# Optimization experiments

Measured on AMD Instinct MI355X. Metric: run time of the kernel, lower is better.

The kernel has to match this reference:

```python
"""Two-layer hybrid decoder trunk in the parallel head-group (Hymba-style) pattern.

16 learned meta tokens are prepended to x (BATCH, SEQ, D_MODEL); every layer then does
  x = x + RMSNorm_post( W_out [ mLSTM_heads(u) ; MLA_heads(u) ] ),  u = RMSNorm_pre(x)
  x = x + RMSNorm_post( SwiGLU( RMSNorm_pre(x) ) )
where [mLSTM ; MLA] both read columns of ONE combined input projection u @ w_in.
The meta positions are dropped at the end: output (BATCH, SEQ, D_MODEL).
"""
import jax, jax.numpy as jnp
from jax import lax

D_MODEL = 4096
BATCH = 1
SEQ = 16384
DEPTH = 2

N_META = 16
MIX_W = D_MODEL
M_HEADS = 4
M_W = MIX_W // 2
M_V = M_W // M_HEADS
M_QK = M_V // 2
M_CHUNK = 64
CONV_W = 4
A_HEADS = 16
A_W = MIX_W - M_W
A_V = A_W // A_HEADS
NOPE = 128
ROPE = 64
Q_LORA = 1536
KV_LORA = 512
Q_BLOCK = 128
ROPE_THETA = 10000.0
NORM_EPS = 1e-6
D_FF = -(-8 * D_MODEL // (3 * 256)) * 256
IN_SIZES = (M_HEADS * M_QK, M_HEADS * M_QK, M_W, M_W, M_HEADS, M_HEADS, Q_LORA, KV_LORA, ROPE)
N_IN = sum(IN_SIZES)
NEG_SCORE = -1e30


def rmsnorm(x, g):
    xf = x.astype(jnp.float32)
    y = xf * lax.rsqrt(jnp.mean(xf * xf, axis=-1, keepdims=True) + NORM_EPS)
    return (y * g.astype(jnp.float32)).astype(x.dtype)


def split_cols(z):
    idx, acc = [], 0
    for s in IN_SIZES[:-1]:
        acc += s
        idx.append(acc)
    return jnp.split(z, idx, axis=-1)


def apply_rope(x, cos, sin):
    half = x.shape[-1] // 2
    x1 = x[..., :half].astype(jnp.float32)
    x2 = x[..., half:].astype(jnp.float32)
    return jnp.concatenate([x1 * cos - x2 * sin, x1 * sin + x2 * cos], axis=-1).astype(x.dtype)


def causal_dwconv(x, w):
    k_w, c = w.shape
    return lax.conv_general_dilated(x, w[:, None, :].astype(x.dtype), window_strides=(1,),
                                    padding=((k_w - 1, 0),), dimension_numbers=('NWC', 'WIO', 'NWC'),
                                    feature_group_count=c)


def mlstm_chunkwise(q, k, v, log_i, log_f):
    B, H, Lp, dk = q.shape
    dv = v.shape[-1]
    nc = Lp // M_CHUNK

    def chunks(t):
        return jnp.moveaxis(t.reshape(B, H, nc, M_CHUNK, *t.shape[3:]), 2, 0)

    tril = jnp.tril(jnp.ones((M_CHUNK, M_CHUNK), dtype=bool))

    def step(carry, xs):
        C, n, m = carry
        qc, kc, vc, li, lf = xs
        qf = qc.astype(jnp.float32)
        kf = kc.astype(jnp.float32)
        vf = vc.astype(jnp.float32)
        b = jnp.cumsum(lf, axis=-1)
        g = b[..., -1]
        d = jnp.where(tril, b[..., :, None] - b[..., None, :] + li[..., None, :], -jnp.inf)
        inter = b + m[..., None]
        m_t = jnp.maximum(inter, jnp.max(d, axis=-1))
        w_inter = jnp.exp(inter - m_t)
        s = jnp.einsum('bhtd,bhsd->bhts', qf, kf) * jnp.exp(d - m_t[..., None])
        num = w_inter[..., None] * jnp.einsum('bhtd,bhde->bhte', qf, C) + jnp.einsum('bhts,bhse->bhte', s, vf)
        den = w_inter * jnp.einsum('bhtd,bhd->bht', qf, n) + jnp.sum(s, axis=-1)
        h = num / jnp.maximum(jnp.abs(den), jnp.exp(-m_t))[..., None]
        a = g[..., None] - b + li
        m_new = jnp.maximum(g + m, jnp.max(a, axis=-1))
        decay = jnp.exp(g + m - m_new)
        wk = kf * jnp.exp(a - m_new[..., None])[..., None]
        C_new = decay[..., None, None] * C + jnp.einsum('bhsd,bhse->bhde', wk, vf)
        n_new = decay[..., None] * n + jnp.sum(wk, axis=2)
        return (C_new, n_new, m_new), h

    init = (jnp.zeros((B, H, dk, dv), jnp.float32), jnp.zeros((B, H, dk), jnp.float32),
            jnp.zeros((B, H), jnp.float32))
    xs = (chunks(q), chunks(k), chunks(v), chunks(log_i), chunks(log_f))
    _, h = lax.scan(step, init, xs)
    return jnp.moveaxis(h, 0, 2).reshape(B, H, Lp, dv)


def mlstm_group(q_in, k_in, v_in, o_pre, i_pre, f_pre, conv_w, b_gates, g_mnorm):
    B, L, _ = v_in.shape
    qk = jax.nn.silu(causal_dwconv(jnp.concatenate([q_in, k_in], axis=-1), conv_w))
    q, k = jnp.split(qk, 2, axis=-1)
    pad = (-L) % M_CHUNK

    def heads(t, dim):
        t = t.reshape(B, L, M_HEADS, dim).transpose(0, 2, 1, 3)
        return jnp.pad(t, ((0, 0), (0, 0), (pad, 0), (0, 0)))

    def gate_pad(t, fill):
        return jnp.pad(jnp.transpose(t, (0, 2, 1)), ((0, 0), (0, 0), (pad, 0)), constant_values=fill)

    log_i = gate_pad(i_pre.astype(jnp.float32) + b_gates[:M_HEADS].astype(jnp.float32), -jnp.inf)
    log_f = gate_pad(jax.nn.log_sigmoid(f_pre.astype(jnp.float32) + b_gates[M_HEADS:].astype(jnp.float32)), 0.0)
    h = mlstm_chunkwise(heads(q, M_QK) * (M_QK ** -0.5), heads(k, M_QK), heads(v_in, M_V), log_i, log_f)
    h = h[:, :, pad:].transpose(0, 2, 1, 3)
    h = rmsnorm(h, g_mnorm.reshape(M_HEADS, M_V))
    return (jax.nn.sigmoid(o_pre.astype(jnp.float32)) * h.reshape(B, L, M_W)).astype(v_in.dtype)


def mla_group(c_q, c_kv, k_rope, g_cq, w_uq, g_ckv, w_ukv, cos, sin):
    B, L, _ = c_q.shape
    q = (rmsnorm(c_q, g_cq) @ w_uq).reshape(B, L, A_HEADS, NOPE + ROPE)
    q = jnp.concatenate([q[..., :NOPE], apply_rope(q[..., NOPE:], cos[:, None, :], sin[:, None, :])], axis=-1)
    kv = (rmsnorm(c_kv, g_ckv) @ w_ukv).reshape(B, L, A_HEADS, NOPE + A_V)
    kr = apply_rope(k_rope, cos, sin)
    k = jnp.concatenate([kv[..., :NOPE], jnp.broadcast_to(kr[:, :, None, :], (B, L, A_HEADS, ROPE))], axis=-1)
    v = kv[..., NOPE:]
    pad = (-L) % Q_BLOCK
    Lp = L + pad
    nb = Lp // Q_BLOCK

    def prep(t):
        return jnp.pad(t, ((0, 0), (pad, 0), (0, 0), (0, 0))).transpose(0, 2, 1, 3)

    q, k, v = prep(q), prep(k), prep(v)
    q_blocks = jnp.moveaxis(q.reshape(B, A_HEADS, nb, Q_BLOCK, NOPE + ROPE), 2, 0)
    key_pos = jnp.arange(Lp)
    key_ok = key_pos >= pad
    scale = (NOPE + ROPE) ** -0.5

    def attend(args):
        qb, start = args
        s = jnp.einsum('bhqd,bhkd->bhqk', qb, k, preferred_element_type=jnp.float32) * scale
        q_pos = start + jnp.arange(Q_BLOCK)
        mask = (key_pos[None, :] <= q_pos[:, None]) & key_ok[None, :]
        p = jax.nn.softmax(jnp.where(mask, s, NEG_SCORE), axis=-1)
        return jnp.einsum('bhqk,bhkd->bhqd', p.astype(v.dtype), v)

    o = lax.map(attend, (q_blocks, jnp.arange(nb) * Q_BLOCK))
    o = jnp.moveaxis(o, 0, 2).reshape(B, A_HEADS, Lp, A_V)[:, :, pad:]
    return o.transpose(0, 2, 1, 3).reshape(B, L, A_W)


def hybrid_layer(x, cos, sin, g_mix_pre, w_in, conv_w, b_gates, g_mnorm, g_cq, w_uq, g_ckv, w_ukv,
                 w_out, g_mix_post, g_ffn_pre, w_gu, w_down, g_ffn_post):
    u = rmsnorm(x, g_mix_pre)
    mq, mk, mv, mo, mi, mf, cq, ckv, kr = split_cols(u @ w_in)
    h_m = mlstm_group(mq, mk, mv, mo, mi, mf, conv_w, b_gates, g_mnorm)
    h_a = mla_group(cq, ckv, kr, g_cq, w_uq, g_ckv, w_ukv, cos, sin)
    mix = jnp.concatenate([h_m, h_a.astype(h_m.dtype)], axis=-1) @ w_out
    x = x + rmsnorm(mix, g_mix_post)
    gate, up = jnp.split(rmsnorm(x, g_ffn_pre) @ w_gu, 2, axis=-1)
    y = (jax.nn.silu(gate) * up) @ w_down
    return x + rmsnorm(y, g_ffn_post)


def setup_inputs(seed: int = 0) -> dict:
    key = jax.random.key(seed)
    ks = jax.random.split(key, 20)
    f32 = jnp.float32

    def nrm(k, shape, scale):
        return jax.random.normal(k, shape, f32) * scale

    def gain(k, shape):
        return 1.0 + 0.05 * jax.random.normal(k, shape, f32)

    f_bias = jnp.linspace(3.0, 6.0, M_HEADS, dtype=f32)[None, :] + 0.1 * jax.random.normal(ks[8], (DEPTH, M_HEADS), f32)
    i_bias = 0.1 * jax.random.normal(ks[9], (DEPTH, M_HEADS), f32)
    return {
        'x': nrm(ks[0], (BATCH, SEQ, D_MODEL), 1.0),
        'meta': nrm(ks[1], (N_META, D_MODEL), 1.0),
        'g_mix_pre': gain(ks[2], (DEPTH, D_MODEL)),
        'w_in': nrm(ks[3], (DEPTH, D_MODEL, N_IN), D_MODEL ** -0.5),
        'conv_w': nrm(ks[4], (DEPTH, CONV_W, 2 * M_HEADS * M_QK), CONV_W ** -0.5),
        'b_gates': jnp.concatenate([i_bias, f_bias], axis=-1),
        'g_mnorm': gain(ks[5], (DEPTH, M_W)),
        'g_cq': gain(ks[6], (DEPTH, Q_LORA)),
        'w_uq': nrm(ks[7], (DEPTH, Q_LORA, A_HEADS * (NOPE + ROPE)), Q_LORA ** -0.5),
        'g_ckv': gain(ks[10], (DEPTH, KV_LORA)),
        'w_ukv': nrm(ks[11], (DEPTH, KV_LORA, A_HEADS * (NOPE + A_V)), KV_LORA ** -0.5),
        'w_out': nrm(ks[12], (DEPTH, MIX_W, D_MODEL), MIX_W ** -0.5),
        'g_mix_post': gain(ks[13], (DEPTH, D_MODEL)),
        'g_ffn_pre': gain(ks[14], (DEPTH, D_MODEL)),
        'w_gu': nrm(ks[15], (DEPTH, D_MODEL, 2 * D_FF), D_MODEL ** -0.5),
        'w_down': nrm(ks[16], (DEPTH, D_FF, D_MODEL), D_FF ** -0.5),
        'g_ffn_post': gain(ks[17], (DEPTH, D_MODEL)),
    }


def reference(x, meta, g_mix_pre, w_in, conv_w, b_gates, g_mnorm, g_cq, w_uq, g_ckv, w_ukv,
              w_out, g_mix_post, g_ffn_pre, w_gu, w_down, g_ffn_post):
    B = x.shape[0]
    h = jnp.concatenate([jnp.broadcast_to(meta[None].astype(x.dtype), (B, N_META, D_MODEL)), x], axis=1)
    L = h.shape[1]
    pos = jnp.arange(L, dtype=jnp.float32)
    inv_freq = ROPE_THETA ** (-jnp.arange(ROPE // 2, dtype=jnp.float32) / (ROPE // 2))
    ang = pos[:, None] * inv_freq[None, :]
    cos, sin = jnp.cos(ang), jnp.sin(ang)
    for l in range(DEPTH):
        h = hybrid_layer(h, cos, sin, g_mix_pre[l], w_in[l], conv_w[l], b_gates[l], g_mnorm[l], g_cq[l],
                         w_uq[l], g_ckv[l], w_ukv[l], w_out[l], g_mix_post[l], g_ffn_pre[l], w_gu[l],
                         w_down[l], g_ffn_post[l])
    return h[:, N_META:]
```

## Files before the change

### kernel.hip

```cpp
#include <hip/hip_runtime.h>
#include <cstdio>
#include <cstdint>

#ifndef MK_PER_PHASE
#define MK_PER_PHASE 0
#endif

#define LAS __attribute__((address_space(3)))
typedef unsigned short bf16_t;
typedef short bf16x8 __attribute__((ext_vector_type(8)));
typedef short s16x4 __attribute__((ext_vector_type(4)));
typedef float f32x4 __attribute__((ext_vector_type(4)));
typedef float f32x16 __attribute__((ext_vector_type(16)));
typedef unsigned u32x4 __attribute__((ext_vector_type(4)));
typedef unsigned u32x2 __attribute__((ext_vector_type(2)));

constexpr int DM = 4096, SEQ = 16384, NMETA = 16;
constexpr int RFIRST = 240;
constexpr int R = 16640;
constexpr int NIN = 8448;
constexpr int ZQ = 0, ZK = 1024, ZV = 2048, ZO = 4096, ZCQ = 6144, ZCKV = 7680, ZKR = 8192, ZGI = 8256, ZGF = 8260;
constexpr int NIN_SRC = 8264;
constexpr int QL = 1536, KVL = 512, NQF = 3072, NKVF = 4096;
constexpr int DFF = 11008, NGU = 22016;
constexpr float EPS = 1e-6f;
constexpr int NCHUNK = R / 64;
constexpr int NQB = R / 256;

constexpr size_t MiB = 1u << 20;
constexpr size_t WS_CTL = 0, CTL_BYTES = 1 * MiB;
constexpr size_t WS_COS = 2 * MiB, WS_SIN = 5 * MiB;
constexpr size_t WS_LI = 8 * MiB, WS_LF = 9 * MiB;
constexpr size_t SZ_WIN = (size_t)NIN * DM * 2, SZ_WUQ = (size_t)NQF * QL * 2, SZ_WUKV = (size_t)NKVF * KVL * 2,
                 SZ_WOUT = (size_t)DM * DM * 2, SZ_WGU = (size_t)NGU * DM * 2, SZ_WDN = (size_t)DM * DFF * 2;
constexpr size_t SZ_WL = SZ_WIN + SZ_WUQ + SZ_WUKV + SZ_WOUT + SZ_WGU + SZ_WDN;
constexpr size_t WS_W = 16 * MiB;
constexpr size_t WS_HRES = WS_W + 2 * SZ_WL;
constexpr size_t WS_U = WS_HRES + (size_t)R * DM * 4;
constexpr size_t WS_Z = WS_U + (size_t)R * DM * 2;
constexpr size_t WS_QC = WS_Z + (size_t)R * NIN * 2;
constexpr size_t WS_KC = WS_QC + (size_t)R * 1024 * 2;
constexpr size_t WS_CQN = WS_KC + (size_t)R * 1024 * 2;
constexpr size_t WS_CKVN = WS_CQN + (size_t)R * QL * 2;
constexpr size_t WS_KRR = WS_CKVN + (size_t)R * KVL * 2;
constexpr size_t WS_QF = WS_KRR + (size_t)R * 64 * 2;
constexpr size_t WS_KVF = WS_QF + (size_t)R * NQF * 2;
constexpr size_t WS_HM = WS_KVF + (size_t)R * NKVF * 2;
constexpr size_t WS_HCAT = WS_HM + (size_t)R * 2048 * 4;
constexpr size_t WS_CST = WS_HCAT + (size_t)R * DM * 2;
constexpr size_t WS_NST = WS_CST + (size_t)3 * 16 * 512 * 64 * 4;
constexpr size_t WS_END = WS_NST + (size_t)3 * 16 * 256 * 4;
static_assert((size_t)R * DFF * 2 <= WS_CKVN - WS_Z, "act overlay fits in z|qc|kc|cqn");
constexpr int CW_BAR = 4096;
constexpr int CW_Q = 16384;
constexpr int CW_P1 = 32768;

__device__ __forceinline__ float bf2f(unsigned short b) { return __uint_as_float(((unsigned)b) << 16); }
__device__ __forceinline__ float bflo(unsigned w) { return __uint_as_float(w << 16); }
__device__ __forceinline__ float bfhi(unsigned w) { return __uint_as_float(w & 0xffff0000u); }
__device__ __forceinline__ unsigned cvt_pk_bf16(float lo, float hi) { unsigned r; asm volatile("v_cvt_pk_bf16_f32 %0, %1, %2" : "=v"(r) : "v"(lo), "v"(hi)); return r; }
__device__ __forceinline__ unsigned short f2bf(float f) { return (unsigned short)(cvt_pk_bf16(f, 0.f) & 0xffffu); }
__device__ __forceinline__ float wave_sum(float v) {
#pragma unroll
    for (int o = 1; o < 64; o <<= 1) v += __shfl_xor(v, o);
    return v;
}
__device__ __forceinline__ float fexp(float x) { return __builtin_amdgcn_exp2f(x * 1.4426950408889634f); }
__device__ __forceinline__ int opaque(int x) { asm volatile("" : "+v"(x)); return x; }
#define LDS_WAIT() asm volatile("s_waitcnt lgkmcnt(0)" ::: "memory")
#define SBAR() __builtin_amdgcn_sched_barrier(0)

#define XB_TMO      128
#define XB_XCNT(j)  (256  + 64 * (j))
#define XB_XSUB(j)  (1280 + 64 * (j))
#define XB_XGEN(j)  (2304 + 64 * (j))
#define XB_TOP      3328
#define XB_TOPGEN   3392
#define XCD_BAR_WORDS 3456
#define XB_SPIN_CAP (1u << 20)

__device__ __forceinline__ unsigned xb_ld(unsigned* p)              { return __hip_atomic_load(p, __ATOMIC_RELAXED, __HIP_MEMORY_SCOPE_AGENT); }
__device__ __forceinline__ unsigned xb_add(unsigned* p, unsigned v) { return __hip_atomic_fetch_add(p, v, __ATOMIC_RELAXED, __HIP_MEMORY_SCOPE_AGENT); }
__device__ __forceinline__ unsigned xb_xcc_id() { return (unsigned)__builtin_amdgcn_s_getreg((3 << 11) | 20) & 0xFu; }
#define XB_SPIN(cond, bar) do { unsigned _sp = 0; while (cond) { __builtin_amdgcn_s_sleep(1); \
    if ((++_sp & 255u) == 0u) { if (xb_ld(&(bar)[XB_TMO])) break; if (_sp > XB_SPIN_CAP) { atomicAdd(&(bar)[XB_TMO], 1u); break; } } } } while (0)

struct XcdBarrier { unsigned* bar; unsigned x; volatile LAS unsigned* st; };

__device__ __forceinline__ XcdBarrier xcd_barrier_post(unsigned* bar, volatile LAS unsigned* st) {
    XcdBarrier b; b.bar = bar; b.x = xb_xcc_id(); b.st = st;
    if (threadIdx.x == 0) (void)xb_add(&bar[XB_XCNT(b.x)], 1u);
    return b;
}
__device__ __forceinline__ void xcd_barrier_complete(unsigned* bar, unsigned x, unsigned& nloc, unsigned& nx) {
    const unsigned G = gridDim.x * gridDim.y * gridDim.z;
    unsigned sum, cnt, mine, sp = 0u;
    for (;;) {
        sum = 0u; cnt = 0u; mine = 0u;
#pragma unroll
        for (unsigned j = 0; j < 16; ++j) { const unsigned c = xb_ld(&bar[XB_XCNT(j)]); sum += c; cnt += (c > 0u) ? 1u : 0u; mine = (j == x) ? c : mine; }
        if (sum == G) break;
        __builtin_amdgcn_s_sleep(1);
        if ((++sp & 255u) == 0u) { if (xb_ld(&bar[XB_TMO])) break; if (sp > XB_SPIN_CAP) { atomicAdd(&bar[XB_TMO], 1u); break; } }
    }
    nloc = mine > 0u ? mine : 1u; nx = cnt > 0u ? cnt : 1u;
}
__device__ __forceinline__ void xcd_barrier(const XcdBarrier& b) {
    asm volatile("s_waitcnt vmcnt(0)" ::: "memory");
    __syncthreads();
    if (threadIdx.x == 0) {
        unsigned* bar = b.bar;
        __builtin_amdgcn_s_waitcnt(0);
        unsigned nloc = b.st[0], nx = b.st[1];
        if (nloc == 0u) { xcd_barrier_complete(bar, b.x, nloc, nx); b.st[0] = nloc; b.st[1] = nx; }
        const unsigned old = xb_add(&bar[XB_XSUB(b.x)], 1u);
        const unsigned gen = old / nloc;
        if (old + 1u == (gen + 1u) * nloc) {
            __builtin_amdgcn_fence(__ATOMIC_RELEASE, "agent");
            asm volatile("s_waitcnt vmcnt(0)" ::: "memory");
            const unsigned og = xb_add(&bar[XB_TOP], 1u);
            const unsigned tg = og / nx;
            if (og + 1u == (tg + 1u) * nx) xb_add(&bar[XB_TOPGEN], 1u);
            else XB_SPIN(xb_ld(&bar[XB_TOPGEN]) == tg, bar);
            __builtin_amdgcn_fence(__ATOMIC_ACQUIRE, "agent");
            xb_add(&bar[XB_XGEN(b.x)], 1u);
            asm volatile("s_waitcnt vmcnt(0)" ::: "memory");
        } else {
            XB_SPIN(xb_ld(&bar[XB_XGEN(b.x)]) == gen, bar);
            __builtin_amdgcn_fence(__ATOMIC_ACQUIRE, "agent");
            asm volatile("s_waitcnt vmcnt(0)" ::: "memory");
        }
    }
    __syncthreads();
}

namespace pg8 {
constexpr int BM = 256, BK = 64, HALF = 128, HTB = HALF * BK * 2, STAGE_BYTES = 8 * HTB, NXCD = 8, WGM = 8;
__device__ __forceinline__ int lds_byte(int r, int c) { const int st = (r >> 4) * 2 + (c >> 5), rr = r & 15, cc = c & 31, ob = rr * 64 + cc * 2; return st * 1024 + (ob ^ (((ob >> 9) & 1) << 5)); }
__device__ __forceinline__ void stage_rc(int b, int& R_, int& C) { const int st = b / 1024, sb = b % 1024, swz = sb ^ (((sb >> 9) & 1) << 5); R_ = (st >> 1) * 16 + swz / 64; C = (st & 1) * 32 + (swz % 64) / 2; }
__device__ __forceinline__ int perm32(int rho) { const int n = rho >> 4, i = rho & 15; return 8 * (i >> 2) + 4 * n + (i & 3); }
struct Unit { int pm, pn; };
struct Gemm { const bf16_t* A; const bf16_t* Bt; int M, N, K, lda, ldb; };
struct StaticOrder {
    int nM, nN, nwg, G, c;
    __device__ void init(int M, int N, int G_, int c_) { nM = M / BM; nN = N / BM; nwg = nM * nN; G = G_; c = c_; }
    __device__ bool next(int i, Unit& u) const {
        const long L = (long)i * G + c; if (L >= nwg) return false;
        int wgid = (int)L; { const int q = nwg / NXCD, r = nwg % NXCD, xcd = wgid % NXCD, off = wgid / NXCD; wgid = (xcd < r ? xcd * (q + 1) : r * (q + 1) + (xcd - r) * q) + off; }
        const int nig = WGM * nN, gid = wgid / nig, fm = gid * WGM, gsz = (nM - fm) < WGM ? (nM - fm) : WGM;
        u.pm = fm + ((wgid % nig) % gsz); u.pn = (wgid % nig) / gsz; return true;
    }
};
struct EpiBf16 {
    static constexpr bool PERM = true;
    bf16_t* O; int ldc;
    __device__ __forceinline__ void operator()(const f32x4 (&acc)[2][2][4][2], const Unit& u, int wr, int wc, int fr, int fq) const {
        const int row0 = u.pm * BM + wr * 64 + fr, col0 = u.pn * BM + wc * 32 + 8 * fq;
#pragma unroll
        for (int ai = 0; ai < 2; ++ai)
#pragma unroll
            for (int m = 0; m < 4; ++m) { bf16_t* rowp = O + (size_t)(row0 + ai * HALF + m * 16) * ldc + col0;
#pragma unroll
                for (int bj = 0; bj < 2; ++bj) { const f32x4 v0 = acc[ai][bj][m][0], v1 = acc[ai][bj][m][1];
                    u32x4 w; w.x = cvt_pk_bf16(v0[0], v0[1]); w.y = cvt_pk_bf16(v0[2], v0[3]); w.z = cvt_pk_bf16(v1[0], v1[1]); w.w = cvt_pk_bf16(v1[2], v1[3]);
                    *(u32x4*)(rowp + bj * HALF) = w; } }
    }
};
__device__ __forceinline__ float silu_mul(float g, float u) { return g * u * __builtin_amdgcn_rcpf(1.0f + __builtin_amdgcn_exp2f(-g * 1.4426950408889634f)); }
struct EpiSwiGLU {
    static constexpr bool PERM = true;
    bf16_t* O; int ldc;
    __device__ __forceinline__ void operator()(const f32x4 (&acc)[2][2][4][2], const Unit& u, int wr, int wc, int fr, int fq) const {
        const int row0 = u.pm * BM + wr * 64 + fr, col0 = u.pn * HALF + wc * 32 + 8 * fq;
#pragma unroll
        for (int ai = 0; ai < 2; ++ai)
#pragma unroll
            for (int m = 0; m < 4; ++m) { bf16_t* rowp = O + (size_t)(row0 + ai * HALF + m * 16) * ldc + col0;
                const f32x4 g0 = acc[ai][0][m][0], g1 = acc[ai][0][m][1], u0 = acc[ai][1][m][0], u1 = acc[ai][1][m][1];
                u32x4 w; w.x = cvt_pk_bf16(silu_mul(g0[0], u0[0]), silu_mul(g0[1], u0[1])); w.y = cvt_pk_bf16(silu_mul(g0[2], u0[2]), silu_mul(g0[3], u0[3]));
                w.z = cvt_pk_bf16(silu_mul(g1[0], u1[0]), silu_mul(g1[1], u1[1])); w.w = cvt_pk_bf16(silu_mul(g1[2], u1[2]), silu_mul(g1[3], u1[3]));
                *(u32x4*)rowp = w; }
    }
};

template <class Epi>
__device__ __forceinline__ void gemm_phase(LAS unsigned char* lds, const Gemm g, const StaticOrder& S, const Epi& E) {
    const int tid = opaque(threadIdx.x), wid = __builtin_amdgcn_readfirstlane(tid >> 6), lane = tid & 63, wr = wid >> 2, wc = wid & 3, fr = lane & 15, fq = lane >> 4;
    const int K = g.K, nt = K / BK;
    unsigned voffA[2], voffB[2];
#pragma unroll
    for (int i = 0; i < 2; ++i) { int R_, C; stage_rc(tid * 16 + i * 8192, R_, C); const int Rb = Epi::PERM ? ((R_ & ~31) + perm32(R_ & 31)) : R_;
        voffA[i] = (unsigned)(R_ * g.lda + C) * 2u; voffB[i] = (unsigned)(Rb * g.ldb + C) * 2u; }
    const size_t kstep = (size_t)(BK * 2);
    const size_t hstepA = (size_t)HALF * g.lda * 2, hstepB = (size_t)HALF * g.ldb * 2;
    const size_t tstepA = 2 * hstepA, tstepB = 2 * hstepB;
    const unsigned ldsw = (unsigned)wid * 1024u;
    const int aoff = lds_byte(wr * 64 + fr, fq * 8), boff = lds_byte(wc * 32 + fr, fq * 8);
#define PG8_SA(b, h) (((b) * 2 + (h)) * HTB)
#define PG8_SB(b, h) ((4 + (b) * 2 + (h)) * HTB)
#define PG8_STAGE(bufoff, gbase, voff) do { _Pragma("unroll") for (int _i = 0; _i < 2; ++_i) \
        __builtin_amdgcn_global_load_lds((const unsigned*)((const char*)(gbase) + (voff)[_i]), (LAS unsigned*)(lds + (bufoff) + ldsw + _i * 8192), 16, 0, 0); } while (0)
#define PG8_LDA(dst, b, h) do { _Pragma("unroll") for (int m = 0; m < 4; ++m) _Pragma("unroll") for (int k = 0; k < 2; ++k) dst[m][k] = *(const LAS bf16x8*)(lds + PG8_SA(b, h) + aoff + m * 2048 + k * 1024); } while (0)
#define PG8_LDB(dst, b, h) do { _Pragma("unroll") for (int n = 0; n < 2; ++n) _Pragma("unroll") for (int k = 0; k < 2; ++k) dst[n][k] = *(const LAS bf16x8*)(lds + PG8_SB(b, h) + boff + n * 2048 + k * 1024); } while (0)
#define PG8_MMA(ai, bj, At, Bt) do { __builtin_amdgcn_s_setprio(1); _Pragma("unroll") for (int m = 0; m < 4; ++m) _Pragma("unroll") for (int n = 0; n < 2; ++n) _Pragma("unroll") for (int k = 0; k < 2; ++k) \
        acc[ai][bj][m][n] = __builtin_amdgcn_mfma_f32_16x16x32_bf16(Bt[n][k], At[m][k], acc[ai][bj][m][n], 0, 0, 0); __builtin_amdgcn_s_setprio(0); } while (0)
#define PG8_WAIT_V(n) asm volatile("s_waitcnt vmcnt(" #n ")" ::: "memory")
#define PG8_WAIT_L(n) asm volatile("s_waitcnt lgkmcnt(" #n ")" ::: "memory")
#define PG8_BAR __builtin_amdgcn_s_barrier()
#define PG8_SCHED __builtin_amdgcn_sched_barrier(0)
    Unit cur, nxt; int ui = 0;
    if (!S.next(0, cur)) return;
    f32x4 acc[2][2][4][2];
#pragma unroll
    for (int a = 0; a < 2; ++a)
#pragma unroll
        for (int b = 0; b < 2; ++b)
#pragma unroll
            for (int m = 0; m < 4; ++m)
#pragma unroll
                for (int n = 0; n < 2; ++n) acc[a][b][m][n] = (f32x4){0.f, 0.f, 0.f, 0.f};
    bf16x8 At[4][2], B0[2][2], B1[2][2];
    const char* cA = (const char*)g.A + (size_t)cur.pm * tstepA; const char* cB = (const char*)g.Bt + (size_t)cur.pn * tstepB;
    PG8_STAGE(PG8_SB(0, 0), cB, voffB); PG8_STAGE(PG8_SA(0, 0), cA, voffA); PG8_STAGE(PG8_SB(0, 1), cB + hstepB, voffB); PG8_STAGE(PG8_SA(0, 1), cA + hstepA, voffA);
    if (wr == 1) PG8_BAR;
    PG8_WAIT_V(4); PG8_BAR;
    PG8_STAGE(PG8_SB(1, 0), cB + kstep, voffB); PG8_STAGE(PG8_SA(1, 0), cA + kstep, voffA); PG8_STAGE(PG8_SB(1, 1), cB + hstepB + kstep, voffB);
    PG8_WAIT_V(6); PG8_BAR;
    for (;;) {
        const bool has_next = S.next(ui + 1, nxt);
        const char* nA = has_next ? (const char*)g.A + (size_t)nxt.pm * tstepA : cA; const char* nB = has_next ? (const char*)g.Bt + (size_t)nxt.pn * tstepB : cB;
        for (int t = 0; t < nt; t += 2) {
            const bool last = (t == nt - 2);
            const char* a1 = cA + (size_t)(t + 1) * kstep;
            const char* a2 = last ? nA : cA + (size_t)(t + 2) * kstep; const char* b2 = last ? nB : cB + (size_t)(t + 2) * kstep;
            const char* a3 = a2 + kstep; const char* b3 = b2 + kstep;
            PG8_LDB(B0, 0, 0); PG8_SCHED; PG8_LDA(At, 0, 0); PG8_STAGE(PG8_SA(1, 1), a1 + hstepA, voffA);
            PG8_WAIT_L(8); PG8_BAR; PG8_WAIT_L(0); PG8_MMA(0, 0, At, B0); PG8_BAR; PG8_SCHED;
            PG8_LDB(B1, 0, 1); PG8_STAGE(PG8_SB(0, 0), b2, voffB);
            PG8_BAR; PG8_WAIT_L(0); PG8_MMA(0, 1, At, B1); PG8_BAR;
            PG8_LDA(At, 0, 1); PG8_STAGE(PG8_SA(0, 0), a2, voffA);
            PG8_BAR; PG8_WAIT_L(0); PG8_MMA(1, 0, At, B0); PG8_BAR; PG8_SCHED;
            PG8_STAGE(PG8_SB(0, 1), b2 + hstepB, voffB);
            PG8_WAIT_V(6); PG8_BAR; PG8_MMA(1, 1, At, B1); PG8_BAR;
            PG8_LDB(B0, 1, 0); PG8_SCHED; PG8_LDA(At, 1, 0); PG8_STAGE(PG8_SA(0, 1), a2 + hstepA, voffA);
            PG8_WAIT_L(8); PG8_BAR; PG8_WAIT_L(0); PG8_MMA(0, 0, At, B0); PG8_BAR; PG8_SCHED;
            PG8_LDB(B1, 1, 1); PG8_STAGE(PG8_SB(1, 0), b3, voffB);
            PG8_BAR; PG8_WAIT_L(0); PG8_MMA(0, 1, At, B1); PG8_BAR;
            PG8_LDA(At, 1, 1); PG8_STAGE(PG8_SA(1, 0), a3, voffA);
            PG8_BAR; PG8_WAIT_L(0); PG8_MMA(1, 0, At, B0); PG8_BAR; PG8_SCHED;
            PG8_STAGE(PG8_SB(1, 1), b3 + hstepB, voffB);
            PG8_WAIT_V(6); PG8_BAR; PG8_MMA(1, 1, At, B1); PG8_BAR;
        }
        E(acc, cur, wr, wc, fr, fq);
        if (!has_next) break;
#pragma unroll
        for (int a = 0; a < 2; ++a)
#pragma unroll
            for (int b = 0; b < 2; ++b)
#pragma unroll
                for (int m = 0; m < 4; ++m)
#pragma unroll
                    for (int n = 0; n < 2; ++n) acc[a][b][m][n] = (f32x4){0.f, 0.f, 0.f, 0.f};
        cur = nxt; cA = nA; cB = nB; ++ui;
    }
    PG8_WAIT_V(0);
    if (wr == 0) PG8_BAR;
    PG8_BAR;
#undef PG8_SA
#undef PG8_SB
#undef PG8_STAGE
#undef PG8_LDA
#undef PG8_LDB
#undef PG8_MMA
#undef PG8_WAIT_V
#undef PG8_WAIT_L
#undef PG8_BAR
#undef PG8_SCHED
}
}


__device__ __forceinline__ void thin_gemm16(LAS unsigned char* lds, const bf16_t* A, int lda, const bf16_t* Bt, int ldb, int K, int N, bf16_t* O, int ldc, int bx, int G) {
    const int tid = opaque(threadIdx.x), wave = __builtin_amdgcn_readfirstlane(tid >> 6), lane = tid & 63, n16 = lane & 15, g = lane >> 4;
    LAS f32x4* red = (LAS f32x4*)lds;
    const int nsteps = K / 32;
    for (int nt = bx; nt < N / 16; nt += G) {
        const bf16_t* ap = A + (size_t)n16 * lda + 8 * g; const bf16_t* bp = Bt + (size_t)(nt * 16 + n16) * ldb + 8 * g;
        f32x4 acc = (f32x4){0.f, 0.f, 0.f, 0.f};
        int ks = wave;
        for (; ks + 24 < nsteps; ks += 32) {
            bf16x8 a0 = *(const bf16x8*)(ap + (size_t)ks * 32), b0 = *(const bf16x8*)(bp + (size_t)ks * 32);
            bf16x8 a1 = *(const bf16x8*)(ap + (size_t)(ks + 8) * 32), b1 = *(const bf16x8*)(bp + (size_t)(ks + 8) * 32);
            bf16x8 a2 = *(const bf16x8*)(ap + (size_t)(ks + 16) * 32), b2 = *(const bf16x8*)(bp + (size_t)(ks + 16) * 32);
            bf16x8 a3 = *(const bf16x8*)(ap + (size_t)(ks + 24) * 32), b3 = *(const bf16x8*)(bp + (size_t)(ks + 24) * 32);
            acc = __builtin_amdgcn_mfma_f32_16x16x32_bf16(a0, b0, acc, 0, 0, 0); acc = __builtin_amdgcn_mfma_f32_16x16x32_bf16(a1, b1, acc, 0, 0, 0);
            acc = __builtin_amdgcn_mfma_f32_16x16x32_bf16(a2, b2, acc, 0, 0, 0); acc = __builtin_amdgcn_mfma_f32_16x16x32_bf16(a3, b3, acc, 0, 0, 0);
        }
        for (; ks < nsteps; ks += 8) { const bf16x8 a0 = *(const bf16x8*)(ap + (size_t)ks * 32), b0 = *(const bf16x8*)(bp + (size_t)ks * 32);
            acc = __builtin_amdgcn_mfma_f32_16x16x32_bf16(a0, b0, acc, 0, 0, 0); }
        red[wave * 64 + lane] = acc;
        __syncthreads();
        if (wave == 0) { f32x4 t = red[lane];
#pragma unroll
            for (int w = 1; w < 8; ++w) t += red[w * 64 + lane];
#pragma unroll
            for (int i = 0; i < 4; ++i) O[(size_t)(4 * g + i) * ldc + nt * 16 + n16] = f2bf(t[i]); }
        __syncthreads();
    }
}

template <int MAP> __device__ __forceinline__ int map_col(int n) {
    if (MAP == 0) return n;
    if (MAP == 1) return n < 6144 ? n : (n < 8256 ? n + 8 : (n < 8264 ? n - 2112 : -1));
    const int T = n >> 8, w = n & 255; return w < 128 ? 128 * T + w : DFF + 128 * T + (w - 128);
}
template <int MAP> __device__ __forceinline__ void cvt_matrix(const float* W, int K, int Nsrc, bf16_t* WT, int Ndst, LAS float* scr, int lane, int gw, int NGW) {
    const int nblk = Ndst / 32, nitems = (K / 64) * nblk;
    for (int item = gw; item < nitems; item += NGW) {
        const int kb = item / nblk, nb = item % nblk, k0 = 64 * kb, n0 = 32 * nb;
        const int src = map_col<MAP>(n0 + (lane & 31));
        const float* wp = W + (size_t)(k0 + (lane >> 5)) * Nsrc + (src >= 0 ? src : 0);
#pragma unroll 8
        for (int i = 0; i < 32; ++i) { const int kk = 2 * i + (lane >> 5); float v = wp[(size_t)(2 * i) * Nsrc]; if (src < 0) v = 0.f; scr[kk * 33 + (lane & 31)] = v; }
        LDS_WAIT();
        const int c = lane & 7;
#pragma unroll
        for (int j = 0; j < 4; ++j) { const int n = (lane >> 3) + 8 * j; const LAS float* s = scr + (8 * c) * 33 + n;
            u32x4 o; o.x = cvt_pk_bf16(s[0 * 33], s[1 * 33]); o.y = cvt_pk_bf16(s[2 * 33], s[3 * 33]); o.z = cvt_pk_bf16(s[4 * 33], s[5 * 33]); o.w = cvt_pk_bf16(s[6 * 33], s[7 * 33]);
            *(u32x4*)(WT + (size_t)(n0 + n) * K + k0 + 8 * c) = o; }
        LDS_WAIT();
    }
}

struct Ptrs {
    const float* in[17]; float* out; unsigned char* ws;
};
__device__ __forceinline__ bf16_t* w_ptr(unsigned char* ws, int l, int which) {
    size_t off = WS_W + (size_t)l * SZ_WL;
    if (which > 0) off += SZ_WIN; if (which > 1) off += SZ_WUQ; if (which > 2) off += SZ_WUKV; if (which > 3) off += SZ_WOUT; if (which > 4) off += SZ_WGU;
    return (bf16_t*)(ws + off);
}

__device__ __forceinline__ void p_prologue(const Ptrs& P, LAS unsigned char* lds, int gw, int NGW, int wave, int lane) {
    lane = opaque(lane); gw = opaque(gw);
    LAS float* scr = (LAS float*)(lds + wave * 8704);
    for (int l = 0; l < 2; ++l) {
        cvt_matrix<1>(P.in[3] + (size_t)l * DM * NIN_SRC, DM, NIN_SRC, w_ptr(P.ws, l, 0), NIN, scr, lane, gw, NGW);
        cvt_matrix<0>(P.in[8] + (size_t)l * QL * NQF, QL, NQF, w_ptr(P.ws, l, 1), NQF, scr, lane, gw, NGW);
        cvt_matrix<0>(P.in[10] + (size_t)l * KVL * NKVF, KVL, NKVF, w_ptr(P.ws, l, 2), NKVF, scr, lane, gw, NGW);
        cvt_matrix<0>(P.in[11] + (size_t)l * DM * DM, DM, DM, w_ptr(P.ws, l, 3), DM, scr, lane, gw, NGW);
        cvt_matrix<2>(P.in[14] + (size_t)l * DM * NGU, DM, NGU, w_ptr(P.ws, l, 4), NGU, scr, lane, gw, NGW);
        cvt_matrix<0>(P.in[15] + (size_t)l * DFF * DM, DFF, DM, w_ptr(P.ws, l, 5), DM, scr, lane, gw, NGW);
    }
    float* cosT = (float*)(P.ws + WS_COS); float* sinT = (float*)(P.ws + WS_SIN);
    for (int idx = gw * 64 + lane; idx < R * 32; idx += NGW * 64) {
        const int r = idx >> 5, i = idx & 31; const int pos = r >= RFIRST ? r - RFIRST : 0;
        const float invf = (float)pow(10000.0, -(double)i / 32.0);
        const float ang = (float)pos * invf;
        cosT[idx] = (float)cos((double)ang); sinT[idx] = (float)sin((double)ang);
    }
    float* hres = (float*)(P.ws + WS_HRES); bf16_t* u = (bf16_t*)(P.ws + WS_U);
    const float* g0 = P.in[2];
    for (int r = gw; r < R; r += NGW) {
        f32x4* hr = (f32x4*)(hres + (size_t)r * DM); u32x2* ur = (u32x2*)(u + (size_t)r * DM);
        if (r < RFIRST) {
#pragma unroll
            for (int j = 0; j < 16; ++j) { hr[64 * j + lane] = (f32x4){0.f, 0.f, 0.f, 0.f}; ur[64 * j + lane] = (u32x2){0u, 0u}; }
            continue;
        }
        const f32x4* src = (const f32x4*)(r < 256 ? P.in[1] + (size_t)(r - RFIRST) * DM : P.in[0] + (size_t)(r - 256) * DM);
        f32x4 v[16]; float ss = 0.f;
#pragma unroll
        for (int j = 0; j < 16; ++j) { v[j] = src[64 * j + lane]; ss += (v[j][0] * v[j][0] + v[j][1] * v[j][1]) + (v[j][2] * v[j][2] + v[j][3] * v[j][3]); }
        const float rs = 1.0f / sqrtf(wave_sum(ss) * (1.0f / DM) + EPS);
#pragma unroll
        for (int j = 0; j < 16; ++j) { hr[64 * j + lane] = v[j]; const f32x4 g = ((const f32x4*)g0)[64 * j + lane];
            ur[64 * j + lane] = (u32x2){cvt_pk_bf16(v[j][0] * rs * g[0], v[j][1] * rs * g[1]), cvt_pk_bf16(v[j][2] * rs * g[2], v[j][3] * rs * g[3])}; }
    }
}

__device__ __forceinline__ void p_resnorm(const bf16_t* y, float* hres, const float* gpost, const float* gnext, bf16_t* u, float* out, int gw, int NGW, int lane) {
    lane = opaque(lane); gw = opaque(gw);
    for (int r = gw; r < R; r += NGW) {
        if (r < RFIRST) continue;
        f32x4* hr = (f32x4*)(hres + (size_t)r * DM); const u32x2* yr = (const u32x2*)(y + (size_t)r * DM);
        f32x4 v[16]; float ss = 0.f;
#pragma unroll
        for (int j = 0; j < 16; ++j) { const u32x2 w = yr[64 * j + lane]; v[j] = (f32x4){bflo(w.x), bfhi(w.x), bflo(w.y), bfhi(w.y)};
            ss += (v[j][0] * v[j][0] + v[j][1] * v[j][1]) + (v[j][2] * v[j][2] + v[j][3] * v[j][3]); }
        const float rs = 1.0f / sqrtf(wave_sum(ss) * (1.0f / DM) + EPS);
        float ss2 = 0.f;
#pragma unroll
        for (int j = 0; j < 16; ++j) { const f32x4 g = ((const f32x4*)gpost)[64 * j + lane]; const f32x4 x = hr[64 * j + lane];
            v[j] = x + v[j] * rs * g; ss2 += (v[j][0] * v[j][0] + v[j][1] * v[j][1]) + (v[j][2] * v[j][2] + v[j][3] * v[j][3]); }
        if (out) {
            if (r >= 256) { f32x4* orow = (f32x4*)(out + (size_t)(r - 256) * DM);
#pragma unroll
                for (int j = 0; j < 16; ++j) orow[64 * j + lane] = v[j]; }
        } else {
            const float rs2 = 1.0f / sqrtf(wave_sum(ss2) * (1.0f / DM) + EPS);
            u32x2* ur = (u32x2*)(u + (size_t)r * DM);
#pragma unroll
            for (int j = 0; j < 16; ++j) { hr[64 * j + lane] = v[j]; const f32x4 g = ((const f32x4*)gnext)[64 * j + lane];
                ur[64 * j + lane] = (u32x2){cvt_pk_bf16(v[j][0] * rs2 * g[0], v[j][1] * rs2 * g[1]), cvt_pk_bf16(v[j][2] * rs2 * g[2], v[j][3] * rs2 * g[3])}; }
        }
    }
}

__device__ __forceinline__ void unpack8(const u32x4 w, float (&f)[8]) {
    f[0] = bflo(w.x); f[1] = bfhi(w.x); f[2] = bflo(w.y); f[3] = bfhi(w.y); f[4] = bflo(w.z); f[5] = bfhi(w.z); f[6] = bflo(w.w); f[7] = bfhi(w.w);
}
__device__ __forceinline__ u32x4 pack8f(const float (&f)[8]) { return (u32x4){cvt_pk_bf16(f[0], f[1]), cvt_pk_bf16(f[2], f[3]), cvt_pk_bf16(f[4], f[5]), cvt_pk_bf16(f[6], f[7])}; }

__device__ __forceinline__ void p_prep(const bf16_t* z, const float* convw, const float* bg, const float* gcq, const float* gckv, const float* cosT, const float* sinT,
                                       bf16_t* qc, bf16_t* kc, float* li, float* lf, bf16_t* cqn, bf16_t* ckvn, bf16_t* krr, int gw, int NGW, int lane) {
    lane = opaque(lane); gw = opaque(gw);
    for (int r = gw; r < R; r += NGW) {
        const bf16_t* zr = z + (size_t)r * NIN;
        if (r < RFIRST) {
            const unsigned zz = (unsigned)opaque(0); const u32x4 zero4 = (u32x4){zz, zz, zz, zz};
#pragma unroll
            for (int j = 0; j < 2; ++j) { *(u32x4*)(qc + (size_t)r * 1024 + 8 * (64 * j + lane)) = zero4; *(u32x4*)(kc + (size_t)r * 1024 + 8 * (64 * j + lane)) = zero4; }
#pragma unroll
            for (int j = 0; j < 3; ++j) *(u32x4*)(cqn + (size_t)r * QL + 8 * (64 * j + lane)) = zero4;
            *(u32x4*)(ckvn + (size_t)r * KVL + 8 * lane) = zero4;
            if (lane < 8) *(u32x4*)(krr + (size_t)r * 64 + 8 * lane) = zero4;
            if (lane < 4) { li[(size_t)r * 4 + lane] = -__builtin_inff(); lf[(size_t)r * 4 + lane] = 0.f; }
            continue;
        }
#pragma unroll
        for (int j = 0; j < 4; ++j) {
            const int c0 = 8 * (64 * j + lane);
            float a[8];
#pragma unroll
            for (int e = 0; e < 8; ++e) a[e] = 0.f;
#pragma unroll
            for (int tap = 0; tap < 4; ++tap) {
                const u32x4 xw = *(const u32x4*)(zr + (ptrdiff_t)(tap - 3) * NIN + c0); float x[8]; unpack8(xw, x);
                const f32x4 w0 = *(const f32x4*)(convw + tap * 2048 + c0), w1 = *(const f32x4*)(convw + tap * 2048 + c0 + 4);
                a[0] += w0[0] * x[0]; a[1] += w0[1] * x[1]; a[2] += w0[2] * x[2]; a[3] += w0[3] * x[3];
                a[4] += w1[0] * x[4]; a[5] += w1[1] * x[5]; a[6] += w1[2] * x[6]; a[7] += w1[3] * x[7];
            }
            const float sc = (c0 < 1024) ? 0.0625f : 1.0f;
#pragma unroll
            for (int e = 0; e < 8; ++e) a[e] = a[e] / (1.0f + __expf(-a[e])) * sc;
            bf16_t* dst = (c0 < 1024) ? qc + (size_t)r * 1024 + c0 : kc + (size_t)r * 1024 + (c0 - 1024);
            *(u32x4*)dst = pack8f(a);
        }
        if (lane < 8) { const float val = bf2f(zr[ZGI + lane]) + bg[lane];
            if (lane < 4) li[(size_t)r * 4 + lane] = val;
            else lf[(size_t)r * 4 + (lane - 4)] = fminf(val, 0.f) - log1pf(__expf(-fabsf(val))); }
        { float x[3][8]; float ss = 0.f;
#pragma unroll
          for (int j = 0; j < 3; ++j) { unpack8(*(const u32x4*)(zr + ZCQ + 8 * (64 * j + lane)), x[j]);
#pragma unroll
              for (int e = 0; e < 8; ++e) ss += x[j][e] * x[j][e]; }
          const float rs = 1.0f / sqrtf(wave_sum(ss) * (1.0f / QL) + EPS);
#pragma unroll
          for (int j = 0; j < 3; ++j) { const int c0 = 8 * (64 * j + lane); const f32x4 g0 = *(const f32x4*)(gcq + c0), g1 = *(const f32x4*)(gcq + c0 + 4);
              float o[8] = {x[j][0] * rs * g0[0], x[j][1] * rs * g0[1], x[j][2] * rs * g0[2], x[j][3] * rs * g0[3], x[j][4] * rs * g1[0], x[j][5] * rs * g1[1], x[j][6] * rs * g1[2], x[j][7] * rs * g1[3]};
              *(u32x4*)(cqn + (size_t)r * QL + c0) = pack8f(o); } }
        { float x[8]; unpack8(*(const u32x4*)(zr + ZCKV + 8 * lane), x); float ss = 0.f;
#pragma unroll
          for (int e = 0; e < 8; ++e) ss += x[e] * x[e];
          const float rs = 1.0f / sqrtf(wave_sum(ss) * (1.0f / KVL) + EPS);
          const f32x4 g0 = *(const f32x4*)(gckv + 8 * lane), g1 = *(const f32x4*)(gckv + 8 * lane + 4);
          float o[8] = {x[0] * rs * g0[0], x[1] * rs * g0[1], x[2] * rs * g0[2], x[3] * rs * g0[3], x[4] * rs * g1[0], x[5] * rs * g1[1], x[6] * rs * g1[2], x[7] * rs * g1[3]};
          *(u32x4*)(ckvn + (size_t)r * KVL + 8 * lane) = pack8f(o); }
        if (lane < 32) { const float x1 = bf2f(zr[ZKR + lane]), x2 = bf2f(zr[ZKR + 32 + lane]); const float c = cosT[(size_t)r * 32 + lane], s = sinT[(size_t)r * 32 + lane];
            krr[(size_t)r * 64 + lane] = f2bf(x1 * c - x2 * s); krr[(size_t)r * 64 + 32 + lane] = f2bf(x1 * s + x2 * c); }
    }
}

__device__ __forceinline__ void p_hcat(const float* hm, const bf16_t* z, const float* gmn, bf16_t* hcat, int gw, int NGW, int lane) {
    lane = opaque(lane); gw = opaque(gw);
    for (int r = gw; r < R; r += NGW) {
        if (r < RFIRST) {
            const unsigned zz = (unsigned)opaque(0); const u32x4 zero4 = (u32x4){zz, zz, zz, zz};
#pragma unroll
            for (int j = 0; j < 8; ++j) *(u32x4*)(hcat + (size_t)r * DM + 8 * (64 * j + lane)) = zero4;
            continue;
        }
#pragma unroll
        for (int h = 0; h < 4; ++h) {
            const int c0 = h * 512 + 8 * lane;
            const f32x4 a = *(const f32x4*)(hm + (size_t)r * 2048 + c0), b = *(const f32x4*)(hm + (size_t)r * 2048 + c0 + 4);
            const float ss = (a[0] * a[0] + a[1] * a[1]) + (a[2] * a[2] + a[3] * a[3]) + (b[0] * b[0] + b[1] * b[1]) + (b[2] * b[2] + b[3] * b[3]);
            const float rs = 1.0f / sqrtf(wave_sum(ss) * (1.0f / 512.0f) + EPS);
            float o[8]; unpack8(*(const u32x4*)(z + (size_t)r * NIN + ZO + c0), o);
            const f32x4 g0 = *(const f32x4*)(gmn + c0), g1 = *(const f32x4*)(gmn + c0 + 4);
            const float hv[8] = {a[0], a[1], a[2], a[3], b[0], b[1], b[2], b[3]}; const float gv[8] = {g0[0], g0[1], g0[2], g0[3], g1[0], g1[1], g1[2], g1[3]};
            float res[8];
#pragma unroll
            for (int e = 0; e < 8; ++e) res[e] = hv[e] * rs * gv[e] / (1.0f + __expf(-o[e]));
            *(u32x4*)(hcat + (size_t)r * DM + c0) = pack8f(res);
        }
    }
}

namespace att {
constexpr float SCALE = 0.07216878364870323f;
constexpr float THR = 8.f;
constexpr int KVBLK = 64, SHM_V = 64 * 128 * 2, SHM_K = 64 * 192 * 2;
constexpr int OFF_V = 0, OFF_K = 2 * SHM_V, OFF_WS = OFF_K + 2 * SHM_K;
__device__ __forceinline__ int v_st(int k, int c) { const int kk = (k & ~0xC) | ((k & 4) << 1) | ((k & 8) >> 1); return ((kk >> 3) * 4 + (c >> 5)) * 512 + ((kk & 7) * 32 + (c & 31)) * 2; }
__device__ __forceinline__ int v_rd_base(int lane) { return ((lane & 3) << 3) | (((lane >> 2) & 3) << 6) | (((lane >> 4) & 1) << 5) | (((lane >> 5) & 1) << 8); }
constexpr int v_rd_off(int d0, int ks, int half) { return d0 * 512 + ks * 4096 + half * 2048; }
__device__ __forceinline__ int crow(int r, int hi) { return (r & 3) + 8 * (r >> 2) + 4 * hi; }
__device__ __forceinline__ int k_off(int row, int ch) { return row * 384 + (((ch & ~7) | ((ch & 7) ^ ((row >> 1) & 7))) << 4); }

__device__ __forceinline__ void partialSM(f32x16& p0, f32x16& p1, float& m_reg, float& mn, float& alpha) {
    float pmax = p0[0];
#pragma unroll
    for (int r = 1; r < 16; ++r) pmax = fmaxf(pmax, p0[r]);
#pragma unroll
    for (int r = 0; r < 16; ++r) pmax = fmaxf(pmax, p1[r]);
    { auto rr = __builtin_amdgcn_permlane32_swap(__float_as_uint(pmax), __float_as_uint(pmax), false, false);
      pmax = fmaxf(__uint_as_float(rr[0]), __uint_as_float(rr[1])); }
    constexpr float C2 = 1.4426950408889634f * SCALE;
    if (__builtin_expect(__all((pmax - m_reg) * SCALE <= THR), 1)) { mn = m_reg; alpha = 1.f; }
    else { mn = fmaxf(m_reg, pmax); alpha = __builtin_amdgcn_exp2f((m_reg - mn) * C2); m_reg = mn; }
    const float mnL = -mn * C2;
#pragma unroll
    for (int r = 0; r < 16; ++r) p0[r] = fmaf(p0[r], C2, mnL);
#pragma unroll
    for (int r = 0; r < 16; ++r) p1[r] = fmaf(p1[r], C2, mnL);
#pragma unroll
    for (int r = 0; r < 16; ++r) p0[r] = __builtin_amdgcn_exp2f(p0[r]);
}
__device__ __forceinline__ void finishSM(f32x16& p0, f32x16& p1, float alpha, float& l_reg, bf16x8& pa0, bf16x8& pa1, bf16x8& pa2, bf16x8& pa3) {
#pragma unroll
    for (int r = 0; r < 16; ++r) p1[r] = __builtin_amdgcn_exp2f(p1[r]);
    float ps = 0;
#pragma unroll
    for (int r = 0; r < 16; ++r) ps += p0[r];
#pragma unroll
    for (int r = 0; r < 16; ++r) ps += p1[r];
    { auto rr = __builtin_amdgcn_permlane32_swap(__float_as_uint(ps), __float_as_uint(ps), false, false);
      ps = __uint_as_float(rr[0]) + __uint_as_float(rr[1]); }
    l_reg = l_reg * alpha + ps;
#define PK4(P, B_, OUT) do { unsigned a0 = cvt_pk_bf16(P[B_+0], P[B_+1]), a1 = cvt_pk_bf16(P[B_+2], P[B_+3]);                          \
        unsigned b0 = cvt_pk_bf16(P[B_+4], P[B_+5]), b1 = cvt_pk_bf16(P[B_+6], P[B_+7]);                                             \
        auto r0 = __builtin_amdgcn_permlane32_swap(a0, b0, false, false); auto r1 = __builtin_amdgcn_permlane32_swap(a1, b1, false, false); \
        u32x4 w = {r0[0], r1[0], r0[1], r1[1]}; OUT = *reinterpret_cast<bf16x8*>(&w); } while (0)
    PK4(p0, 0, pa0); PK4(p0, 8, pa1); PK4(p1, 0, pa2); PK4(p1, 8, pa3);
#undef PK4
}
template <int KB>
__device__ __forceinline__ void qkt(f32x16& p0, f32x16& p1, LAS const char* K_lds, int r32, int hi, const bf16x8* qr) {
    p0 = f32x16{}; p1 = f32x16{};
    LAS const char* kb[4];
#pragma unroll
    for (int dd = 0; dd < 4; ++dd) kb[dd] = K_lds + KB * SHM_K + k_off(r32, dd * 2 + hi);
#pragma unroll
    for (int d0 = 0; d0 < 12; ++d0) { LAS const char* a = kb[d0 & 3] + (d0 >> 2) * 128;
        const bf16x8 b0 = *reinterpret_cast<LAS const bf16x8*>(a);
        const bf16x8 b1 = *reinterpret_cast<LAS const bf16x8*>(a + 32 * 384);
        p0 = __builtin_amdgcn_mfma_f32_32x32x16_bf16(b0, qr[d0], p0, 0, 0, 0);
        p1 = __builtin_amdgcn_mfma_f32_32x32x16_bf16(b1, qr[d0], p1, 0, 0, 0); }
}
template <int VB>
__device__ __forceinline__ void pv_tile(f32x16* o, unsigned vb0, bf16x8 pa0, bf16x8 pa1, bf16x8 pa2, bf16x8 pa3) {
#define TRRD(dst, off) asm volatile("ds_read_b64_tr_b16 %0, %1 offset:%2" : "=&v"(dst) : "v"(vb0), "i"(off) : "memory")
#define PV_D0(d0) do { s16x4 l0, l1, l2, l3, h0, h1, h2, h3; constexpr int b_ = VB * SHM_V + v_rd_off(d0, 0, 0); \
        TRRD(l0, b_); TRRD(h0, b_ + 2048); TRRD(l1, b_ + 4096); TRRD(h1, b_ + 6144); TRRD(l2, b_ + 8192); TRRD(h2, b_ + 10240); TRRD(l3, b_ + 12288); TRRD(h3, b_ + 14336); \
        asm volatile("s_waitcnt lgkmcnt(0)" ::: "memory"); SBAR();   \
        o[d0] = __builtin_amdgcn_mfma_f32_32x32x16_bf16(pa0, (bf16x8){l0[0], l0[1], l0[2], l0[3], h0[0], h0[1], h0[2], h0[3]}, o[d0], 0, 0, 0);   \
        o[d0] = __builtin_amdgcn_mfma_f32_32x32x16_bf16(pa1, (bf16x8){l1[0], l1[1], l1[2], l1[3], h1[0], h1[1], h1[2], h1[3]}, o[d0], 0, 0, 0);   \
        o[d0] = __builtin_amdgcn_mfma_f32_32x32x16_bf16(pa2, (bf16x8){l2[0], l2[1], l2[2], l2[3], h2[0], h2[1], h2[2], h2[3]}, o[d0], 0, 0, 0);   \
        o[d0] = __builtin_amdgcn_mfma_f32_32x32x16_bf16(pa3, (bf16x8){l3[0], l3[1], l3[2], l3[3], h3[0], h3[1], h3[2], h3[3]}, o[d0], 0, 0, 0); } while (0)
    PV_D0(0); PV_D0(1); PV_D0(2); PV_D0(3);
#undef PV_D0
#undef TRRD
}

__device__ __forceinline__ void attn_unit(LAS char* lds, int head, int qb, const bf16_t* qf, const bf16_t* kvf, const bf16_t* krr,
                                          const float* cosT, const float* sinT, bf16_t* hcat) {
    const int tid = opaque(threadIdx.x), wid = __builtin_amdgcn_readfirstlane(tid >> 6), lane = tid & 63, r32 = lane & 31, hi = lane >> 5;
    const int row_w0 = qb * 256 + wid * 32, qrow = row_w0 + r32;
    LAS char* V_lds = lds + OFF_V; LAS char* K_lds = lds + OFF_K;
    LAS float* wsf = (LAS float*)(lds + OFF_WS) + wid * 64; LAS float* li_l = wsf; LAS float* al_l = wsf + 32;
    bf16x8 qr[12];
    { const bf16_t* qp = qf + (size_t)qrow * NQF + head * 192 + hi * 8;
#pragma unroll
      for (int d0 = 0; d0 < 12; ++d0) qr[d0] = *(const bf16x8*)(qp + d0 * 16);
#pragma unroll
      for (int pp = 0; pp < 2; ++pp) {
          const int i0 = pp * 16 + hi * 8;
          const f32x4 c0 = *(const f32x4*)(cosT + (size_t)qrow * 32 + i0), c1 = *(const f32x4*)(cosT + (size_t)qrow * 32 + i0 + 4);
          const f32x4 s0 = *(const f32x4*)(sinT + (size_t)qrow * 32 + i0), s1 = *(const f32x4*)(sinT + (size_t)qrow * 32 + i0 + 4);
          const float cc[8] = {c0[0], c0[1], c0[2], c0[3], c1[0], c1[1], c1[2], c1[3]}, sn[8] = {s0[0], s0[1], s0[2], s0[3], s1[0], s1[1], s1[2], s1[3]};
          float x1[8], x2[8], y1[8], y2[8];
          unpack8(*reinterpret_cast<u32x4*>(&qr[8 + pp]), x1); unpack8(*reinterpret_cast<u32x4*>(&qr[10 + pp]), x2);
#pragma unroll
          for (int e = 0; e < 8; ++e) { y1[e] = x1[e] * cc[e] - x2[e] * sn[e]; y2[e] = x1[e] * sn[e] + x2[e] * cc[e]; }
          u32x4 w1 = pack8f(y1), w2 = pack8f(y2);
          qr[8 + pp] = *reinterpret_cast<bf16x8*>(&w1); qr[10 + pp] = *reinterpret_cast<bf16x8*>(&w2);
      } }
    const int NT = 4 * qb + 1;
    float m_reg = -1e30f, l_reg = 0; f32x16 o[4] = {};
    const int krow = tid >> 3, kc8 = tid & 7;
    const int kwr = krow * 384 + ((kc8 ^ ((krow >> 1) & 7)) << 4);
    const int sr = tid >> 4, sc = (tid & 15) * 8;
    const int vst0 = v_st(sr, sc), vst1 = v_st(32 + sr, sc);
    const unsigned vb0 = (unsigned)(uintptr_t)V_lds + (unsigned)v_rd_base(lane);
    bf16x8 sk[3], sv[2];
#define LOADT(t) do { const int kb_ = (3 + (t)) * KVBLK; const bf16_t* kp_ = kvf + (size_t)(kb_ + krow) * NKVF + head * 256 + kc8 * 8; \
        sk[0] = *(const bf16x8*)kp_; sk[1] = *(const bf16x8*)(kp_ + 64); sk[2] = *(const bf16x8*)(krr + (size_t)(kb_ + krow) * 64 + kc8 * 8); \
        sv[0] = *(const bf16x8*)(kvf + (size_t)(kb_ + sr) * NKVF + head * 256 + 128 + sc); sv[1] = *(const bf16x8*)(kvf + (size_t)(kb_ + 32 + sr) * NKVF + head * 256 + 128 + sc); } while (0)
#define WRITET(bf) do { _Pragma("unroll") for (int i = 0; i < 3; ++i) *(LAS bf16x8*)(K_lds + (bf) * SHM_K + kwr + 128 * i) = sk[i]; \
        *(LAS bf16x8*)(V_lds + (bf) * SHM_V + vst0) = sv[0]; *(LAS bf16x8*)(V_lds + (bf) * SHM_V + vst1) = sv[1]; } while (0)
#define RESC(a) do { if (__any((a) < 1.f)) { if (hi == 0) al_l[r32] = (a); asm volatile("s_waitcnt lgkmcnt(0)" ::: "memory");              \
                     _Pragma("unroll") for (int d_ = 0; d_ < 4; ++d_) _Pragma("unroll") for (int r = 0; r < 16; ++r) o[d_][r] *= al_l[crow(r, hi)]; } } while (0)
#define STEP(t, BUF) do { \
        if ((t) + 1 < NT) LOADT((t) + 1); \
        f32x16 p0, p1; float mn, alpha; bf16x8 pa0, pa1, pa2, pa3; \
        qkt<BUF>(p0, p1, K_lds, r32, hi, qr); \
        { const int kb_ = (3 + (t)) * KVBLK; \
          if (kb_ + KVBLK - 1 > row_w0 || kb_ < RFIRST) { const float NEG = -__builtin_inff(); \
            _Pragma("unroll") for (int r = 0; r < 16; ++r) { const int key0 = kb_ + crow(r, hi); \
                if (key0 > qrow || key0 < RFIRST) p0[r] = NEG; if (key0 + 32 > qrow || key0 + 32 < RFIRST) p1[r] = NEG; } } } \
        partialSM(p0, p1, m_reg, mn, alpha); \
        RESC(alpha); \
        finishSM(p0, p1, alpha, l_reg, pa0, pa1, pa2, pa3); SBAR(); \
        pv_tile<BUF>(o, vb0, pa0, pa1, pa2, pa3); \
        if ((t) + 1 < NT) WRITET((BUF) ^ 1); \
        __syncthreads(); } while (0)
    LOADT(0); WRITET(0); __syncthreads();
    for (int t = 0; t < NT; t += 2) {
        STEP(t, 0);
        if (t + 1 < NT) STEP(t + 1, 1);
    }
    if (hi == 0) li_l[r32] = l_reg; asm volatile("s_waitcnt lgkmcnt(0)" ::: "memory");
    float rli[16];
#pragma unroll
    for (int r = 0; r < 16; ++r) rli[r] = __builtin_amdgcn_rcpf(li_l[crow(r, hi)]);
    bf16_t* Ow = hcat + (size_t)row_w0 * DM + 2048 + head * 128;
#pragma unroll
    for (int r = 0; r < 16; ++r) { const int orow = crow(r, hi);
#pragma unroll
        for (int d0 = 0; d0 < 4; ++d0) { const float v = o[d0][r] * rli[r]; const float vn = __shfl_xor(v, 1);
            if ((r32 & 1) == 0 && row_w0 + orow >= RFIRST) *(unsigned*)(Ow + (size_t)orow * DM + d0 * 32 + r32) = cvt_pk_bf16(v, vn); } }
#undef LOADT
#undef WRITET
#undef RESC
#undef STEP
}
}

namespace mls {
constexpr int QP = 528, VP = 272, SP = 144;
constexpr int Q_OFF = 0, K_OFF = 33792, V_OFF = 67584, S_OFF = 84992, SC_OFF = 94208, DEN_OFF = 110592, N_OFF = 110848, GC_OFF = 112896;
__device__ __forceinline__ f32x4 mfma16(bf16x8 a, bf16x8 b, f32x4 c) { return __builtin_amdgcn_mfma_f32_16x16x32_bf16(a, b, c, 0, 0, 0); }
#define TR64(dst, addr, off) asm volatile("ds_read_b64_tr_b16 %0, %1 offset:%2" : "=&v"(dst) : "v"(addr), "i"(off) : "memory")

__device__ __forceinline__ void mlstm_unit(LAS unsigned char* lds, int h, int sl, int grp, int so, const bf16_t* qc, const bf16_t* kc, const bf16_t* z, const float* li, const float* lf, float* hm, float* cst, float* nst, unsigned* p1cnt, unsigned* tmo) {
    const int tid = opaque(threadIdx.x), wave = __builtin_amdgcn_readfirstlane(tid >> 6), lane = tid & 63, n16 = lane & 15, g = lane >> 4;
    const int tq = (lane >> 2) & 3, tp = lane & 3;
    const unsigned lbase = (unsigned)(uintptr_t)lds;
    LAS float* sc_u = (LAS float*)(lds + SC_OFF + wave * 2048); LAS float* sc_vv = sc_u + 64; LAS float* sc_wi = sc_u + 128; LAS float* sc_fl = sc_u + 192; LAS float* sc_ew = sc_u + 256;
    LAS float* den_l = (LAS float*)(lds + DEN_OFF); LAS float* nbuf = (LAS float*)(lds + N_OFF);
    const int dvb = sl * 128 + wave * 16;
    f32x4 Cacc[16];
#pragma unroll
    for (int i = 0; i < 16; ++i) Cacc[i] = (f32x4){0.f, 0.f, 0.f, 0.f};
    float m_c = 0.f;
    nbuf[tid] = 0.f;
    const int u16 = h * 4 + sl;
    const int c_beg = grp == 0 ? 3 : (grp == 1 ? 67 : (grp == 2 ? 131 : 195)), c_end = grp == 0 ? 67 : (grp == 1 ? 131 : (grp == 2 ? 195 : NCHUNK));
    float coef0 = 0.f, coef1 = 0.f, coef2 = 0.f;
    if (grp > 0) {
        LAS float* gC = (LAS float*)(lds + GC_OFF); LAS float* vmC = gC + 264;
        for (int c = 3 + wave; c < c_beg; c += 8) {
            const float li_t = li[((size_t)c * 64 + lane) * 4 + h], lf_t = lf[((size_t)c * 64 + lane) * 4 + h];
            float b = lf_t;
#pragma unroll
            for (int o = 1; o < 64; o <<= 1) { const float t_ = __shfl_up(b, o); if (lane >= o) b += t_; }
            float vm = li_t - b;
#pragma unroll
            for (int o = 1; o < 64; o <<= 1) vm = fmaxf(vm, __shfl_xor(vm, o));
            if (lane == 63) { gC[c] = b; vmC[c] = vm; }
        }
        __syncthreads();
        float m = 0.f, mS1 = 0.f, mS2 = 0.f, mS3 = 0.f, G1 = 0.f, G2 = 0.f;
        for (int c = 3; c < c_beg; ++c) { const float gg = gC[c]; m = fmaxf(gg + m, gg + vmC[c]);
            if (c >= 67 && c < 131) G1 += gg; if (c >= 131 && c < 195) G2 += gg;
            if (c == 66) mS1 = m; if (c == 130) mS2 = m; if (c == 194) mS3 = m; }
        m_c = m;
        const float P1 = fexp(G1 + mS1 - mS2), P2 = fexp(G2 + mS2 - mS3);
        if (grp == 1) { coef0 = 1.f; }
        else if (grp == 2) { coef0 = P1; coef1 = 1.f; }
        else { coef0 = P2 * P1; coef1 = P2; coef2 = 1.f; }
    }
    bf16x8 sq[4], sk[4], sv[2]; float pli, plf;
    const int srow = tid >> 5, sch = tid & 31, vrow0 = tid >> 4, vch = tid & 15;
    const bf16_t* gq = qc + (size_t)srow * 1024 + h * 256 + sch * 8; const bf16_t* gk = kc + (size_t)srow * 1024 + h * 256 + sch * 8;
    const bf16_t* gv = z + (size_t)vrow0 * NIN + ZV + h * 512 + sl * 128 + vch * 8;
    LAS unsigned char* wq = lds + Q_OFF + srow * QP + sch * 16; LAS unsigned char* wv = lds + V_OFF + vrow0 * VP + vch * 16;
#define ML_LOAD(c) do { const size_t r0_ = (size_t)(c) * 64; \
        _Pragma("unroll") for (int i = 0; i < 4; ++i) { sq[i] = *(const bf16x8*)(gq + (r0_ + 16 * i) * 1024); sk[i] = *(const bf16x8*)(gk + (r0_ + 16 * i) * 1024); } \
        sv[0] = *(const bf16x8*)(gv + r0_ * NIN); sv[1] = *(const bf16x8*)(gv + (r0_ + 32) * NIN); pli = li[(r0_ + lane) * 4 + h]; plf = lf[(r0_ + lane) * 4 + h]; } while (0)
#define ML_WRITE() do { _Pragma("unroll") for (int i = 0; i < 4; ++i) { *(LAS bf16x8*)(wq + i * 16 * QP) = sq[i]; *(LAS bf16x8*)(wq + (K_OFF - Q_OFF) + i * 16 * QP) = sk[i]; } \
        *(LAS bf16x8*)(wv) = sv[0]; *(LAS bf16x8*)(wv + 32 * VP) = sv[1]; } while (0)
    LAS const unsigned char* qrow_b = lds + Q_OFF + n16 * QP + g * 16;
    LAS const unsigned char* qsub_b = lds + Q_OFF + n16 * QP + (g >> 1) * 16 + (g & 1) * 8;
    LAS const unsigned char* srow_b = lds + S_OFF + n16 * SP + g * 16;
    const unsigned ktr_b = lbase + K_OFF + (8 * g + tq) * QP + (tp >> 1) * 16 + (tp & 1) * 8;
    const unsigned vtr_b = lbase + V_OFF + (8 * g + tq) * VP + (2 * wave + (tp >> 1)) * 16 + (tp & 1) * 8;
    if (!so && grp > 0) {
        if (tid == 0) { unsigned sp = 0;
            while (__hip_atomic_load(p1cnt, __ATOMIC_RELAXED, __HIP_MEMORY_SCOPE_AGENT) < 48u) { __builtin_amdgcn_s_sleep(8);
                if ((++sp & 255u) == 0u) { if (__hip_atomic_load(tmo, __ATOMIC_RELAXED, __HIP_MEMORY_SCOPE_AGENT)) break; if (sp > (1u << 22)) { atomicAdd(tmo, 1u); break; } } }
            __builtin_amdgcn_fence(__ATOMIC_ACQUIRE, "agent");
            asm volatile("s_waitcnt vmcnt(0)" ::: "memory"); }
        __syncthreads();
        float nacc = 0.f;
#pragma unroll
        for (int gp = 0; gp < 3; ++gp) { const float cf = gp == 0 ? coef0 : (gp == 1 ? coef1 : coef2);
            if (gp < grp) { const f32x4* src = (const f32x4*)(cst + (((size_t)gp * 16 + u16) * 512 + tid) * 64);
#pragma unroll
                for (int i = 0; i < 16; ++i) Cacc[i] += cf * src[i];
                if (tid < 256) nacc += cf * nst[((size_t)gp * 16 + u16) * 256 + tid]; } }
        if (tid < 256) nbuf[(c_beg & 1) * 256 + tid] = nacc;
    }
    ML_LOAD(c_beg); ML_WRITE(); __syncthreads();
    for (int c = c_beg; c < c_end; ++c) {
        const float li_t = pli, lf_t = plf;
        if (c + 1 < c_end) ML_LOAD(c + 1);
        const size_t r0 = (size_t)c * 64;
        float b = lf_t;
#pragma unroll
        for (int o = 1; o < 64; o <<= 1) { const float t_ = __shfl_up(b, o); if (lane >= o) b += t_; }
        const float vv = li_t - b;
        float pm = vv;
#pragma unroll
        for (int o = 1; o < 64; o <<= 1) { const float t_ = __shfl_up(pm, o); if (lane >= o) pm = fmaxf(pm, t_); }
        const float gl = __shfl(b, 63), vvmax = __shfl(pm, 63);
        const float mt_ = fmaxf(b + m_c, b + pm);
        const float u_t = b - mt_;
        const float m_next = fmaxf(gl + m_c, gl + vvmax);
        const float decay = fexp(gl + m_c - m_next);
        sc_u[lane] = u_t; sc_vv[lane] = vv; sc_wi[lane] = fexp(u_t + m_c); sc_fl[lane] = fexp(-mt_); sc_ew[lane] = fexp(gl + vv - m_next);
        LDS_WAIT();
        f32x4 acc[4];
        if (!so) {
        {
            const int tT = wave >> 1, sT0 = 2 * (wave & 1);
            f32x4 s0 = (f32x4){0.f, 0.f, 0.f, 0.f}, s1 = s0;
            if (sT0 <= tT) {
                LAS const unsigned char* ab = qrow_b + tT * 16 * QP; LAS const unsigned char* bb = qrow_b + (K_OFF - Q_OFF) + sT0 * 16 * QP;
#pragma unroll
                for (int ks = 0; ks < 8; ++ks) {
                    const bf16x8 a = *(const LAS bf16x8*)(ab + ks * 64);
                    const bf16x8 b0 = *(const LAS bf16x8*)(bb + ks * 64);
                    const bf16x8 b1 = *(const LAS bf16x8*)(bb + 16 * QP + ks * 64);
                    s0 = mfma16(a, b0, s0); s1 = mfma16(a, b1, s1);
                }
            }
#pragma unroll
            for (int jj = 0; jj < 2; ++jj) {
                const int s_ = 16 * (sT0 + jj) + n16; const float vvs = sc_vv[s_];
#pragma unroll
                for (int i = 0; i < 4; ++i) { const int t_ = 16 * tT + 4 * g + i;
                    const float sv_ = (jj == 0 ? s0[i] : s1[i]);
                    const float val = (s_ <= t_) ? sv_ * fexp(sc_u[t_] + vvs) : 0.f;
                    *(LAS unsigned short*)(lds + S_OFF + t_ * SP + s_ * 2) = f2bf(val); }
            }
        }
#pragma unroll
        for (int mt = 0; mt < 4; ++mt) acc[mt] = (f32x4){0.f, 0.f, 0.f, 0.f};
#pragma unroll
        for (int i = 0; i < 8; ++i) {
            u32x4 bw; bw.x = cvt_pk_bf16(Cacc[2 * i][0], Cacc[2 * i][1]); bw.y = cvt_pk_bf16(Cacc[2 * i][2], Cacc[2 * i][3]);
            bw.z = cvt_pk_bf16(Cacc[2 * i + 1][0], Cacc[2 * i + 1][1]); bw.w = cvt_pk_bf16(Cacc[2 * i + 1][2], Cacc[2 * i + 1][3]);
            const bf16x8 bfr = *reinterpret_cast<bf16x8*>(&bw);
#pragma unroll
            for (int mt = 0; mt < 4; ++mt) {
                const u32x2 lo = *(const LAS u32x2*)(qsub_b + mt * 16 * QP + i * 64);
                const u32x2 hi2 = *(const LAS u32x2*)(qsub_b + mt * 16 * QP + i * 64 + 32);
                u32x4 aw = (u32x4){lo.x, lo.y, hi2.x, hi2.y};
                acc[mt] = mfma16(*reinterpret_cast<bf16x8*>(&aw), bfr, acc[mt]); }
        }
#pragma unroll
        for (int mt = 0; mt < 4; ++mt)
#pragma unroll
            for (int i = 0; i < 4; ++i) acc[mt][i] *= sc_wi[16 * mt + 4 * g + i];
        __syncthreads();
        }
        LAS const float* ncur = nbuf + (c & 1) * 256; LAS float* nnext = nbuf + ((c + 1) & 1) * 256;
        if (!so) {
            const int t_ = 8 * wave + (lane >> 3), seg = lane & 7;
            float sv8[8]; unpack8(*(const LAS u32x4*)(lds + S_OFF + t_ * SP + seg * 16), sv8);
            float rsum = ((sv8[0] + sv8[1]) + (sv8[2] + sv8[3])) + ((sv8[4] + sv8[5]) + (sv8[6] + sv8[7]));
            float qn = 0.f;
#pragma unroll
            for (int cc = 0; cc < 4; ++cc) { float q8[8]; unpack8(*(const LAS u32x4*)(lds + Q_OFF + t_ * QP + (4 * seg + cc) * 16), q8);
                const f32x4 n0 = *(const LAS f32x4*)(ncur + 32 * seg + 8 * cc), n1 = *(const LAS f32x4*)(ncur + 32 * seg + 8 * cc + 4);
                qn += (q8[0] * n0[0] + q8[1] * n0[1]) + (q8[2] * n0[2] + q8[3] * n0[3]) + (q8[4] * n1[0] + q8[5] * n1[1]) + (q8[6] * n1[2] + q8[7] * n1[3]); }
            rsum += __shfl_xor(rsum, 1); rsum += __shfl_xor(rsum, 2); rsum += __shfl_xor(rsum, 4);
            qn += __shfl_xor(qn, 1); qn += __shfl_xor(qn, 2); qn += __shfl_xor(qn, 4);
            if (seg == 0) den_l[t_] = 1.0f / fmaxf(fabsf(sc_wi[t_] * qn + rsum), sc_fl[t_]);
        }
        if (tid < 256) { float nn = decay * ncur[tid]; LAS const unsigned char* kp = lds + K_OFF + tid * 2;
#pragma unroll 8
            for (int s_ = 0; s_ < 64; ++s_) nn += sc_ew[s_] * bf2f(*(const LAS unsigned short*)(kp + s_ * QP));
            nnext[tid] = nn; }
        bf16x8 vB[2];
        { s16x4 l0, h0, l1, h1;
          TR64(l0, vtr_b, 0); TR64(h0, vtr_b, 4 * VP); TR64(l1, vtr_b, 32 * VP); TR64(h1, vtr_b, 36 * VP); LDS_WAIT(); SBAR();
          vB[0] = (bf16x8){l0[0], l0[1], l0[2], l0[3], h0[0], h0[1], h0[2], h0[3]}; vB[1] = (bf16x8){l1[0], l1[1], l1[2], l1[3], h1[0], h1[1], h1[2], h1[3]}; }
        if (!so) {
#pragma unroll
        for (int ks = 0; ks < 2; ++ks)
#pragma unroll
            for (int mt = 0; mt < 4; ++mt) {
                const bf16x8 a = *(const LAS bf16x8*)(srow_b + mt * 16 * SP + ks * 64);
                acc[mt] = mfma16(a, vB[ks], acc[mt]); }
        __syncthreads();
        { float* hp = hm + (r0 + 4 * g) * 2048 + h * 512 + dvb + n16;
#pragma unroll
          for (int mt = 0; mt < 4; ++mt)
#pragma unroll
            for (int i = 0; i < 4; ++i) { const int t_ = 16 * mt + 4 * g + i;
                hp[(size_t)(16 * mt + i) * 2048] = acc[mt][i] * den_l[t_]; } }
        }
        bf16x8 vBs[2];
#pragma unroll
        for (int ks = 0; ks < 2; ++ks) { float f8[8]; unpack8(*reinterpret_cast<u32x4*>(&vB[ks]), f8);
#pragma unroll
            for (int j = 0; j < 8; ++j) f8[j] *= sc_ew[32 * ks + 8 * g + j];
            u32x4 w = pack8f(f8); vBs[ks] = *reinterpret_cast<bf16x8*>(&w); }
#pragma unroll
        for (int i = 0; i < 16; ++i) Cacc[i] *= decay;
#define ML_UPD(ks, ib) do { s16x4 l0, h0, l1, h1, l2, h2, l3, h3; constexpr int o_ = (ks) * 32 * QP + (ib) * 32; \
            TR64(l0, ktr_b, o_); TR64(h0, ktr_b, o_ + 4 * QP); TR64(l1, ktr_b, o_ + 32); TR64(h1, ktr_b, o_ + 32 + 4 * QP); \
            TR64(l2, ktr_b, o_ + 64); TR64(h2, ktr_b, o_ + 64 + 4 * QP); TR64(l3, ktr_b, o_ + 96); TR64(h3, ktr_b, o_ + 96 + 4 * QP); LDS_WAIT(); SBAR(); \
            Cacc[(ib) + 0] = mfma16((bf16x8){l0[0], l0[1], l0[2], l0[3], h0[0], h0[1], h0[2], h0[3]}, vBs[ks], Cacc[(ib) + 0]); \
            Cacc[(ib) + 1] = mfma16((bf16x8){l1[0], l1[1], l1[2], l1[3], h1[0], h1[1], h1[2], h1[3]}, vBs[ks], Cacc[(ib) + 1]); \
            Cacc[(ib) + 2] = mfma16((bf16x8){l2[0], l2[1], l2[2], l2[3], h2[0], h2[1], h2[2], h2[3]}, vBs[ks], Cacc[(ib) + 2]); \
            Cacc[(ib) + 3] = mfma16((bf16x8){l3[0], l3[1], l3[2], l3[3], h3[0], h3[1], h3[2], h3[3]}, vBs[ks], Cacc[(ib) + 3]); } while (0)
        ML_UPD(0, 0); ML_UPD(0, 4); ML_UPD(0, 8); ML_UPD(0, 12); ML_UPD(1, 0); ML_UPD(1, 4); ML_UPD(1, 8); ML_UPD(1, 12);
#undef ML_UPD
        m_c = m_next;
        __syncthreads();
        if (c + 1 < c_end) ML_WRITE();
        __syncthreads();
    }
    if (so) {
        f32x4* dst = (f32x4*)(cst + (((size_t)grp * 16 + u16) * 512 + tid) * 64);
#pragma unroll
        for (int i = 0; i < 16; ++i) dst[i] = Cacc[i];
        if (tid < 256) nst[((size_t)grp * 16 + u16) * 256 + tid] = nbuf[(c_end & 1) * 256 + tid];
        asm volatile("s_waitcnt vmcnt(0)" ::: "memory");
        __syncthreads();
        if (tid == 0) { __builtin_amdgcn_fence(__ATOMIC_RELEASE, "agent"); asm volatile("s_waitcnt vmcnt(0)" ::: "memory");
            __hip_atomic_fetch_add(p1cnt, 1u, __ATOMIC_RELAXED, __HIP_MEMORY_SCOPE_AGENT); }
    }
#undef ML_LOAD
#undef ML_WRITE
}
#undef TR64
}

constexpr int LDS_BYTES = 147456;
constexpr int MISC_OFF = 131072 + 4096;
constexpr int NPHASE = 21;
struct Args { Ptrs p; int ph_lo, ph_hi; };

__global__ void __launch_bounds__(512, 2) fwd_kernel(Args args) {
    extern __shared__ __attribute__((aligned(16))) unsigned char lds_raw[];
    LAS unsigned char* lds = (LAS unsigned char*)lds_raw;
    volatile LAS unsigned* MISC = (volatile LAS unsigned*)(lds + MISC_OFF);
    const int tid = threadIdx.x, lane = tid & 63, wave = __builtin_amdgcn_readfirstlane(tid >> 6);
    const int G = gridDim.x; const int bx = blockIdx.x;
    const int gw = bx * 8 + wave, NGW = G * 8;
    const Ptrs& P = args.p;
    unsigned char* ws = P.ws;
    unsigned* ctl = (unsigned*)(ws + WS_CTL);
    if (tid < 64) MISC[tid] = 0u;
    __syncthreads();
#if MK_PER_PHASE
    XcdBarrier bar; bar.bar = ctl + CW_BAR; bar.x = 0; bar.st = nullptr;
#define GRID_BAR() do { } while (0)
#else
    XcdBarrier bar = xcd_barrier_post(ctl + CW_BAR, MISC + 8);
#define GRID_BAR() xcd_barrier(bar)
#endif
    const int lo = args.ph_lo, hi = args.ph_hi;
#ifndef PH_MASK
#define PH_MASK 0xFFFF
#endif
#define PHON(t) (((PH_MASK) >> (t)) & 1)
#ifndef DUP_MASK
#define DUP_MASK 0
#endif
#define NREP(t) ((((DUP_MASK) >> (t)) & 1) ? 2 : 1)
#define IN(k) (lo <= (k) && (k) < hi)
#define BOTH(k) (IN(k) && IN((k) + 1))

    float* hres = (float*)(ws + WS_HRES); bf16_t* u = (bf16_t*)(ws + WS_U); bf16_t* z = (bf16_t*)(ws + WS_Z);
    bf16_t* qc = (bf16_t*)(ws + WS_QC); bf16_t* kc = (bf16_t*)(ws + WS_KC); bf16_t* cqn = (bf16_t*)(ws + WS_CQN); bf16_t* ckvn = (bf16_t*)(ws + WS_CKVN);
    bf16_t* krr = (bf16_t*)(ws + WS_KRR); bf16_t* qf = (bf16_t*)(ws + WS_QF); bf16_t* kvf = (bf16_t*)(ws + WS_KVF); float* hm = (float*)(ws + WS_HM);
    bf16_t* hcat = (bf16_t*)(ws + WS_HCAT); bf16_t* mix = z; bf16_t* act = z; bf16_t* yb = kvf;
    float* cosT = (float*)(ws + WS_COS); float* sinT = (float*)(ws + WS_SIN); float* li = (float*)(ws + WS_LI); float* lf = (float*)(ws + WS_LF);

    if (PHON(0) && IN(0)) { for (int rep = 0; rep < NREP(0); ++rep) { p_prologue(P, lds, gw, NGW, wave, lane); if (BOTH(0)) GRID_BAR(); } }

#pragma unroll 1
    for (int l = 0; l < 2; ++l) {
        const int pb = 1 + 10 * l;
        if (PHON(1) && IN(pb + 0)) { for (int rep = 0; rep < NREP(1); ++rep) {
            pg8::Gemm g{u, w_ptr(ws, l, 0), R, NIN, DM, DM, DM}; pg8::StaticOrder S; S.init(R, NIN, G, bx);
            pg8::EpiBf16 E{z, NIN};
            pg8::gemm_phase<pg8::EpiBf16>(lds, g, S, E);
            if (BOTH(pb + 0)) GRID_BAR();
        } }
        if (PHON(2) && IN(pb + 1)) { for (int rep = 0; rep < NREP(2); ++rep) {
            p_prep(z, P.in[4] + (size_t)l * 4 * 2048, P.in[5] + l * 8, P.in[7] + (size_t)l * QL, P.in[9] + (size_t)l * KVL, cosT, sinT, qc, kc, li, lf, cqn, ckvn, krr, gw, NGW, lane);
            if (BOTH(pb + 1)) GRID_BAR();
        } }
        if (PHON(3) && IN(pb + 2)) { for (int rep = 0; rep < NREP(3); ++rep) {
#pragma unroll 1
            for (int gi = 0; gi < 2; ++gi) {
                const int Kg = gi ? KVL : QL, Ng = gi ? NKVF : NQF; const bf16_t* Ag = gi ? ckvn : cqn; bf16_t* Og = gi ? kvf : qf;
                pg8::Gemm g{Ag + (size_t)256 * Kg, w_ptr(ws, l, gi ? 2 : 1), SEQ, Ng, Kg, Kg, Kg};
                pg8::StaticOrder S; S.init(SEQ, Ng, G, bx);
                pg8::EpiBf16 E{Og + (size_t)256 * Ng, Ng}; pg8::gemm_phase<pg8::EpiBf16>(lds, g, S, E);
                __syncthreads();
                thin_gemm16(lds, Ag + (size_t)RFIRST * Kg, Kg, w_ptr(ws, l, gi ? 2 : 1), Kg, Kg, Ng, Og + (size_t)RFIRST * Ng, Ng, bx, G);
                __syncthreads();
            }
            if (BOTH(pb + 2)) GRID_BAR();
        } }
        if (PHON(4) && IN(pb + 3)) { for (int rep = 0; rep < NREP(4); ++rep) {
            unsigned* qhead = ctl + CW_Q + 64 * l + 1024 * rep;
            constexpr int NUNITS = 48 + 64 + NQB * 16;
            unsigned* p1cnt = ctl + CW_P1 + 64 * l + 1024 * rep; float* cst = (float*)(ws + WS_CST); float* nst = (float*)(ws + WS_NST);
            for (;;) {
                __syncthreads();
                if (tid == 0) MISC[0] = __hip_atomic_fetch_add(qhead, 1u, __ATOMIC_RELAXED, __HIP_MEMORY_SCOPE_AGENT);
                __syncthreads();
                const int un = (int)MISC[0];
                if (un >= NUNITS) break;
                if (un < 112) { if (!PHON(16) && !(rep == 1 && PHON(18))) { const int so = un < 48, v_ = so ? un : un - 48;
                    mls::mlstm_unit(lds, (v_ & 15) >> 2, v_ & 3, v_ >> 4, so, qc, kc, z, li, lf, hm, cst, nst, p1cnt, ctl + CW_BAR + XB_TMO); } }
                else if (!PHON(17) && !(rep == 1 && PHON(19))) { const int i = un - 112; att::attn_unit((LAS char*)lds, i & 15, (NQB - 1) - (i >> 4), qf, kvf, krr, cosT, sinT, hcat); }
            }
            if (BOTH(pb + 3)) GRID_BAR();
        } }
        if (PHON(5) && IN(pb + 4)) { for (int rep = 0; rep < NREP(5); ++rep) {
            p_hcat(hm, z, P.in[6] + (size_t)l * 2048, hcat, gw, NGW, lane);
            if (BOTH(pb + 4)) GRID_BAR();
        } }
        if (PHON(6) && IN(pb + 5)) { for (int rep = 0; rep < NREP(6); ++rep) {
            pg8::Gemm g{hcat + (size_t)256 * DM, w_ptr(ws, l, 3), SEQ, DM, DM, DM, DM}; pg8::StaticOrder S; S.init(SEQ, DM, G, bx);
            pg8::EpiBf16 E{mix + (size_t)256 * DM, DM}; pg8::gemm_phase<pg8::EpiBf16>(lds, g, S, E);
            __syncthreads();
            thin_gemm16(lds, hcat + (size_t)RFIRST * DM, DM, w_ptr(ws, l, 3), DM, DM, DM, mix + (size_t)RFIRST * DM, DM, bx, G);
            if (BOTH(pb + 5)) GRID_BAR();
        } }
        if (PHON(7) && IN(pb + 6)) {
            p_resnorm(mix, hres, P.in[12] + (size_t)l * DM, P.in[13] + (size_t)l * DM, u, nullptr, gw, NGW, lane);
            if (BOTH(pb + 6)) GRID_BAR();
        }
        if (PHON(8) && IN(pb + 7)) { for (int rep = 0; rep < NREP(8); ++rep) {
            pg8::Gemm g{u, w_ptr(ws, l, 4), R, NGU, DM, DM, DM}; pg8::StaticOrder S; S.init(R, NGU, G, bx);
            pg8::EpiSwiGLU E{act, DFF}; pg8::gemm_phase<pg8::EpiSwiGLU>(lds, g, S, E);
            if (BOTH(pb + 7)) GRID_BAR();
        } }
        if (PHON(9) && IN(pb + 8)) { for (int rep = 0; rep < NREP(9); ++rep) {
            pg8::Gemm g{act + (size_t)256 * DFF, w_ptr(ws, l, 5), SEQ, DM, DFF, DFF, DFF}; pg8::StaticOrder S; S.init(SEQ, DM, G, bx);
            pg8::EpiBf16 E{yb + (size_t)256 * DM, DM}; pg8::gemm_phase<pg8::EpiBf16>(lds, g, S, E);
            __syncthreads();
            thin_gemm16(lds, act + (size_t)RFIRST * DFF, DFF, w_ptr(ws, l, 5), DFF, DFF, DM, yb + (size_t)RFIRST * DM, DM, bx, G);
            if (BOTH(pb + 8)) GRID_BAR();
        } }
        if (PHON(10) && IN(pb + 9)) {
            if (l == 0) p_resnorm(yb, hres, P.in[16], P.in[2] + DM, u, nullptr, gw, NGW, lane);
            else p_resnorm(yb, hres, P.in[16] + DM, nullptr, nullptr, P.out, gw, NGW, lane);
            if (BOTH(pb + 9)) GRID_BAR();
        }
    }
#undef IN
#undef BOTH
}

extern "C" void kernel_launch(void* const* d_in, const int* in_sizes, int n_in, void* d_out, int out_size, void* d_ws, size_t ws_size, hipStream_t stream) {
    static int grid = 0;
    if (grid == 0) {
        if (n_in != 17 || out_size != SEQ * DM || ws_size < WS_END) { fprintf(stderr, "kernel_launch: unexpected shapes (n_in %d, out %d, ws %zu < %zu)\n", n_in, out_size, ws_size, (size_t)WS_END); grid = -1; return; }
        int dev = 0, cus = 0, per_cu = 0;
        if (hipGetDevice(&dev) != hipSuccess || hipDeviceGetAttribute(&cus, hipDeviceAttributeMultiprocessorCount, dev) != hipSuccess) { grid = -1; return; }
        if (hipFuncSetAttribute((const void*)fwd_kernel, hipFuncAttributeMaxDynamicSharedMemorySize, LDS_BYTES) != hipSuccess) { fprintf(stderr, "kernel_launch: hipFuncSetAttribute failed\n"); grid = -1; return; }
        if (hipOccupancyMaxActiveBlocksPerMultiprocessor(&per_cu, (const void*)fwd_kernel, 512, LDS_BYTES) != hipSuccess || per_cu < 1) fprintf(stderr, "kernel_launch: occupancy query reports %d\n", per_cu);
        (void)hipGetLastError();
        grid = cus;
    }
    if (grid < 0) return;
    (void)hipMemsetAsync((char*)d_ws + WS_CTL, 0, CTL_BYTES, stream);
    Args a{};
    for (int i = 0; i < 17; ++i) a.p.in[i] = (const float*)d_in[i];
    a.p.out = (float*)d_out; a.p.ws = (unsigned char*)d_ws;
#if MK_PER_PHASE
    for (int ph = 0; ph < NPHASE; ++ph) { a.ph_lo = ph; a.ph_hi = ph + 1; hipLaunchKernelGGL(fwd_kernel, dim3(grid), dim3(512), LDS_BYTES, stream, a); }
#else
    a.ph_lo = 0; a.ph_hi = NPHASE;
    hipLaunchKernelGGL(fwd_kernel, dim3(grid), dim3(512), LDS_BYTES, stream, a);
#endif
}
```

Baseline: 15.52 ms.

## Pre-tile MLA K/V into swizzled per-head tiles, bf16 residual, XCD-local attention queues

```diff
diff --git a/kernel.hip b/kernel.hip
--- a/kernel.hip
+++ b/kernel.hip
@@ -49,10 +49,13 @@
 constexpr size_t WS_HCAT = WS_HM + (size_t)R * 2048 * 4;
 constexpr size_t WS_CST = WS_HCAT + (size_t)R * DM * 2;
 constexpr size_t WS_NST = WS_CST + (size_t)3 * 16 * 512 * 64 * 4;
-constexpr size_t WS_END = WS_NST + (size_t)3 * 16 * 256 * 4;
+constexpr size_t WS_VT = WS_NST + (size_t)3 * 16 * 256 * 4;
+constexpr size_t WS_END = WS_VT + (size_t)16 * 260 * 16384;
+constexpr size_t WS_KT = WS_KVF;
 static_assert((size_t)R * DFF * 2 <= WS_CKVN - WS_Z, "act overlay fits in z|qc|kc|cqn");
 constexpr int CW_BAR = 4096;
 constexpr int CW_Q = 16384;
+constexpr int CW_QA = 49152;
 constexpr int CW_P1 = 32768;
 
 __device__ __forceinline__ float bf2f(unsigned short b) { return __uint_as_float(((unsigned)b) << 16); }
@@ -134,6 +137,16 @@
     __syncthreads();
 }
 
+
+constexpr int KT_BYTES = 24576, VT_BYTES = 16384, NTILE = 260;
+__device__ __forceinline__ int kt_off(int row, int ch) { return row * 384 + (((ch & ~7) | ((ch & 7) ^ ((row >> 1) & 7))) << 4); }
+__device__ __forceinline__ int vt_off(int k, int c) { const int kk = (k & ~0xC) | ((k & 4) << 1) | ((k & 8) >> 1); return ((kk >> 3) * 4 + (c >> 5)) * 512 + ((kk & 7) * 32 + (c & 31)) * 2; }
+__device__ __forceinline__ unsigned char* kv_dst(unsigned char* kt, unsigned char* vt, int head, int row, int cl) {
+    const int tile = row >> 6, rl = row & 63;
+    return cl < 128 ? kt + ((size_t)head * NTILE + tile) * KT_BYTES + kt_off(rl, cl >> 3)
+                    : vt + ((size_t)head * NTILE + tile) * VT_BYTES + vt_off(rl, cl - 128);
+}
+
 namespace pg8 {
 constexpr int BM = 256, BK = 64, HALF = 128, HTB = HALF * BK * 2, STAGE_BYTES = 8 * HTB, NXCD = 8, WGM = 8;
 __device__ __forceinline__ int lds_byte(int r, int c) { const int st = (r >> 4) * 2 + (c >> 5), rr = r & 15, cc = c & 31, ob = rr * 64 + cc * 2; return st * 1024 + (ob ^ (((ob >> 9) & 1) << 5)); }
@@ -164,6 +177,21 @@
                 for (int bj = 0; bj < 2; ++bj) { const f32x4 v0 = acc[ai][bj][m][0], v1 = acc[ai][bj][m][1];
                     u32x4 w; w.x = cvt_pk_bf16(v0[0], v0[1]); w.y = cvt_pk_bf16(v0[2], v0[3]); w.z = cvt_pk_bf16(v1[0], v1[1]); w.w = cvt_pk_bf16(v1[2], v1[3]);
                     *(u32x4*)(rowp + bj * HALF) = w; } }
+    }
+};
+struct EpiKV {
+    static constexpr bool PERM = true;
+    unsigned char* kt; unsigned char* vt; int row_off;
+    __device__ __forceinline__ void operator()(const f32x4 (&acc)[2][2][4][2], const Unit& u, int wr, int wc, int fr, int fq) const {
+        const int row0 = row_off + u.pm * BM + wr * 64 + fr, cl0 = wc * 32 + 8 * fq;
+#pragma unroll
+        for (int ai = 0; ai < 2; ++ai)
+#pragma unroll
+            for (int m = 0; m < 4; ++m) { const int row = row0 + ai * HALF + m * 16;
+#pragma unroll
+                for (int bj = 0; bj < 2; ++bj) { const f32x4 v0 = acc[ai][bj][m][0], v1 = acc[ai][bj][m][1];
+                    u32x4 w; w.x = cvt_pk_bf16(v0[0], v0[1]); w.y = cvt_pk_bf16(v0[2], v0[3]); w.z = cvt_pk_bf16(v1[0], v1[1]); w.w = cvt_pk_bf16(v1[2], v1[3]);
+                    *(u32x4*)kv_dst(kt, vt, u.pn, row, bj * HALF + cl0) = w; } }
     }
 };
 __device__ __forceinline__ float silu_mul(float g, float u) { return g * u * __builtin_amdgcn_rcpf(1.0f + __builtin_amdgcn_exp2f(-g * 1.4426950408889634f)); }
@@ -280,7 +308,10 @@
 }
 
 
-__device__ __forceinline__ void thin_gemm16(LAS unsigned char* lds, const bf16_t* A, int lda, const bf16_t* Bt, int ldb, int K, int N, bf16_t* O, int ldc, int bx, int G) {
+struct ThinStoreRow { bf16_t* O; int ldc; __device__ __forceinline__ void operator()(int r, int c, float v) const { O[(size_t)r * ldc + c] = f2bf(v); } };
+struct ThinStoreKV { unsigned char* kt; unsigned char* vt; __device__ __forceinline__ void operator()(int r, int c, float v) const { *(bf16_t*)(kv_dst(kt, vt, c >> 8, RFIRST + r, c & 248) + (c & 7) * 2) = f2bf(v); } };
+template <class St>
+__device__ __forceinline__ void thin_gemm16(LAS unsigned char* lds, const bf16_t* A, int lda, const bf16_t* Bt, int ldb, int K, int N, const St& store, int bx, int G) {
     const int tid = opaque(threadIdx.x), wave = __builtin_amdgcn_readfirstlane(tid >> 6), lane = tid & 63, n16 = lane & 15, g = lane >> 4;
     LAS f32x4* red = (LAS f32x4*)lds;
     const int nsteps = K / 32;
@@ -304,7 +335,7 @@
 #pragma unroll
             for (int w = 1; w < 8; ++w) t += red[w * 64 + lane];
 #pragma unroll
-            for (int i = 0; i < 4; ++i) O[(size_t)(4 * g + i) * ldc + nt * 16 + n16] = f2bf(t[i]); }
+            for (int i = 0; i < 4; ++i) store(4 * g + i, nt * 16 + n16, t[i]); }
         __syncthreads();
     }
 }
@@ -359,13 +390,13 @@
         const float ang = (float)pos * invf;
         cosT[idx] = (float)cos((double)ang); sinT[idx] = (float)sin((double)ang);
     }
-    float* hres = (float*)(P.ws + WS_HRES); bf16_t* u = (bf16_t*)(P.ws + WS_U);
+    bf16_t* hres = (bf16_t*)(P.ws + WS_HRES); bf16_t* u = (bf16_t*)(P.ws + WS_U);
     const float* g0 = P.in[2];
     for (int r = gw; r < R; r += NGW) {
-        f32x4* hr = (f32x4*)(hres + (size_t)r * DM); u32x2* ur = (u32x2*)(u + (size_t)r * DM);
+        u32x2* hr = (u32x2*)(hres + (size_t)r * DM); u32x2* ur = (u32x2*)(u + (size_t)r * DM);
         if (r < RFIRST) {
 #pragma unroll
-            for (int j = 0; j < 16; ++j) { hr[64 * j + lane] = (f32x4){0.f, 0.f, 0.f, 0.f}; ur[64 * j + lane] = (u32x2){0u, 0u}; }
+            for (int j = 0; j < 16; ++j) { hr[64 * j + lane] = (u32x2){0u, 0u}; ur[64 * j + lane] = (u32x2){0u, 0u}; }
             continue;
         }
         const f32x4* src = (const f32x4*)(r < 256 ? P.in[1] + (size_t)(r - RFIRST) * DM : P.in[0] + (size_t)(r - 256) * DM);
@@ -374,46 +405,51 @@
         for (int j = 0; j < 16; ++j) { v[j] = src[64 * j + lane]; ss += (v[j][0] * v[j][0] + v[j][1] * v[j][1]) + (v[j][2] * v[j][2] + v[j][3] * v[j][3]); }
         const float rs = 1.0f / sqrtf(wave_sum(ss) * (1.0f / DM) + EPS);
 #pragma unroll
-        for (int j = 0; j < 16; ++j) { hr[64 * j + lane] = v[j]; const f32x4 g = ((const f32x4*)g0)[64 * j + lane];
+        for (int j = 0; j < 16; ++j) { hr[64 * j + lane] = (u32x2){cvt_pk_bf16(v[j][0], v[j][1]), cvt_pk_bf16(v[j][2], v[j][3])}; const f32x4 g = ((const f32x4*)g0)[64 * j + lane];
             ur[64 * j + lane] = (u32x2){cvt_pk_bf16(v[j][0] * rs * g[0], v[j][1] * rs * g[1]), cvt_pk_bf16(v[j][2] * rs * g[2], v[j][3] * rs * g[3])}; }
     }
 }
 
-__device__ __forceinline__ void p_resnorm(const bf16_t* y, float* hres, const float* gpost, const float* gnext, bf16_t* u, float* out, int gw, int NGW, int lane) {
+__device__ __forceinline__ void unpack8(const u32x4 w, float (&f)[8]) {
+    f[0] = bflo(w.x); f[1] = bfhi(w.x); f[2] = bflo(w.y); f[3] = bfhi(w.y); f[4] = bflo(w.z); f[5] = bfhi(w.z); f[6] = bflo(w.w); f[7] = bfhi(w.w);
+}
+__device__ __forceinline__ u32x4 pack8f(const float (&f)[8]) { return (u32x4){cvt_pk_bf16(f[0], f[1]), cvt_pk_bf16(f[2], f[3]), cvt_pk_bf16(f[4], f[5]), cvt_pk_bf16(f[6], f[7])}; }
+
+__device__ __forceinline__ void p_resnorm(const bf16_t* y, bf16_t* hres, bf16_t* hres_o, const float* gpost, const float* gnext, bf16_t* u, float* out, int gw, int NGW, int lane) {
     lane = opaque(lane); gw = opaque(gw);
     for (int r = gw; r < R; r += NGW) {
         if (r < RFIRST) continue;
-        f32x4* hr = (f32x4*)(hres + (size_t)r * DM); const u32x2* yr = (const u32x2*)(y + (size_t)r * DM);
-        f32x4 v[16]; float ss = 0.f;
-#pragma unroll
-        for (int j = 0; j < 16; ++j) { const u32x2 w = yr[64 * j + lane]; v[j] = (f32x4){bflo(w.x), bfhi(w.x), bflo(w.y), bfhi(w.y)};
-            ss += (v[j][0] * v[j][0] + v[j][1] * v[j][1]) + (v[j][2] * v[j][2] + v[j][3] * v[j][3]); }
+        const u32x4* hr = (const u32x4*)(hres + (size_t)r * DM); const u32x4* yr = (const u32x4*)(y + (size_t)r * DM);
+        float v[8][8]; u32x4 xw[8]; float ss = 0.f;
+#pragma unroll
+        for (int j = 0; j < 8; ++j) { unpack8(yr[64 * j + lane], v[j]); xw[j] = hr[64 * j + lane];
+#pragma unroll
+            for (int e = 0; e < 8; ++e) ss += v[j][e] * v[j][e]; }
         const float rs = 1.0f / sqrtf(wave_sum(ss) * (1.0f / DM) + EPS);
         float ss2 = 0.f;
 #pragma unroll
-        for (int j = 0; j < 16; ++j) { const f32x4 g = ((const f32x4*)gpost)[64 * j + lane]; const f32x4 x = hr[64 * j + lane];
-            v[j] = x + v[j] * rs * g; ss2 += (v[j][0] * v[j][0] + v[j][1] * v[j][1]) + (v[j][2] * v[j][2] + v[j][3] * v[j][3]); }
+        for (int j = 0; j < 8; ++j) { const f32x4 g0 = ((const f32x4*)gpost)[2 * (64 * j + lane)], g1 = ((const f32x4*)gpost)[2 * (64 * j + lane) + 1]; float x[8]; unpack8(xw[j], x);
+            const float gg[8] = {g0[0], g0[1], g0[2], g0[3], g1[0], g1[1], g1[2], g1[3]};
+#pragma unroll
+            for (int e = 0; e < 8; ++e) { v[j][e] = x[e] + v[j][e] * rs * gg[e]; ss2 += v[j][e] * v[j][e]; } }
         if (out) {
             if (r >= 256) { f32x4* orow = (f32x4*)(out + (size_t)(r - 256) * DM);
 #pragma unroll
-                for (int j = 0; j < 16; ++j) orow[64 * j + lane] = v[j]; }
+                for (int j = 0; j < 8; ++j) { orow[2 * (64 * j + lane)] = (f32x4){v[j][0], v[j][1], v[j][2], v[j][3]}; orow[2 * (64 * j + lane) + 1] = (f32x4){v[j][4], v[j][5], v[j][6], v[j][7]}; } }
         } else {
             const float rs2 = 1.0f / sqrtf(wave_sum(ss2) * (1.0f / DM) + EPS);
-            u32x2* ur = (u32x2*)(u + (size_t)r * DM);
-#pragma unroll
-            for (int j = 0; j < 16; ++j) { hr[64 * j + lane] = v[j]; const f32x4 g = ((const f32x4*)gnext)[64 * j + lane];
-                ur[64 * j + lane] = (u32x2){cvt_pk_bf16(v[j][0] * rs2 * g[0], v[j][1] * rs2 * g[1]), cvt_pk_bf16(v[j][2] * rs2 * g[2], v[j][3] * rs2 * g[3])}; }
-        }
-    }
-}
-
-__device__ __forceinline__ void unpack8(const u32x4 w, float (&f)[8]) {
-    f[0] = bflo(w.x); f[1] = bfhi(w.x); f[2] = bflo(w.y); f[3] = bfhi(w.y); f[4] = bflo(w.z); f[5] = bfhi(w.z); f[6] = bflo(w.w); f[7] = bfhi(w.w);
-}
-__device__ __forceinline__ u32x4 pack8f(const float (&f)[8]) { return (u32x4){cvt_pk_bf16(f[0], f[1]), cvt_pk_bf16(f[2], f[3]), cvt_pk_bf16(f[4], f[5]), cvt_pk_bf16(f[6], f[7])}; }
+            u32x4* ur = (u32x4*)(u + (size_t)r * DM); u32x4* ho = (u32x4*)(hres_o + (size_t)r * DM);
+#pragma unroll
+            for (int j = 0; j < 8; ++j) { ho[64 * j + lane] = pack8f(v[j]);
+                const f32x4 g0 = ((const f32x4*)gnext)[2 * (64 * j + lane)], g1 = ((const f32x4*)gnext)[2 * (64 * j + lane) + 1];
+                const float o[8] = {v[j][0] * rs2 * g0[0], v[j][1] * rs2 * g0[1], v[j][2] * rs2 * g0[2], v[j][3] * rs2 * g0[3], v[j][4] * rs2 * g1[0], v[j][5] * rs2 * g1[1], v[j][6] * rs2 * g1[2], v[j][7] * rs2 * g1[3]};
+                ur[64 * j + lane] = pack8f(o); }
+        }
+    }
+}
 
 __device__ __forceinline__ void p_prep(const bf16_t* z, const float* convw, const float* bg, const float* gcq, const float* gckv, const float* cosT, const float* sinT,
-                                       bf16_t* qc, bf16_t* kc, float* li, float* lf, bf16_t* cqn, bf16_t* ckvn, bf16_t* krr, int gw, int NGW, int lane) {
+                                       bf16_t* qc, bf16_t* kc, float* li, float* lf, bf16_t* cqn, bf16_t* ckvn, unsigned char* ktp, LAS unsigned char* lds_scr, int gw, int NGW, int lane) {
     lane = opaque(lane); gw = opaque(gw);
     for (int r = gw; r < R; r += NGW) {
         const bf16_t* zr = z + (size_t)r * NIN;
@@ -424,7 +460,6 @@
 #pragma unroll
             for (int j = 0; j < 3; ++j) *(u32x4*)(cqn + (size_t)r * QL + 8 * (64 * j + lane)) = zero4;
             *(u32x4*)(ckvn + (size_t)r * KVL + 8 * lane) = zero4;
-            if (lane < 8) *(u32x4*)(krr + (size_t)r * 64 + 8 * lane) = zero4;
             if (lane < 4) { li[(size_t)r * 4 + lane] = -__builtin_inff(); lf[(size_t)r * 4 + lane] = 0.f; }
             continue;
         }
@@ -467,8 +502,16 @@
           const f32x4 g0 = *(const f32x4*)(gckv + 8 * lane), g1 = *(const f32x4*)(gckv + 8 * lane + 4);
           float o[8] = {x[0] * rs * g0[0], x[1] * rs * g0[1], x[2] * rs * g0[2], x[3] * rs * g0[3], x[4] * rs * g1[0], x[5] * rs * g1[1], x[6] * rs * g1[2], x[7] * rs * g1[3]};
           *(u32x4*)(ckvn + (size_t)r * KVL + 8 * lane) = pack8f(o); }
-        if (lane < 32) { const float x1 = bf2f(zr[ZKR + lane]), x2 = bf2f(zr[ZKR + 32 + lane]); const float c = cosT[(size_t)r * 32 + lane], s = sinT[(size_t)r * 32 + lane];
-            krr[(size_t)r * 64 + lane] = f2bf(x1 * c - x2 * s); krr[(size_t)r * 64 + 32 + lane] = f2bf(x1 * s + x2 * c); }
+        { LAS unsigned short* ks = (LAS unsigned short*)(lds_scr);
+          if (lane < 32) { const float x1 = bf2f(zr[ZKR + lane]), x2 = bf2f(zr[ZKR + 32 + lane]); const float c = cosT[(size_t)r * 32 + lane], s = sinT[(size_t)r * 32 + lane];
+              ks[lane] = f2bf(x1 * c - x2 * s); ks[32 + lane] = f2bf(x1 * s + x2 * c); }
+          LDS_WAIT();
+          const u32x4 kv8 = *(const LAS u32x4*)(lds_scr + (lane & 7) * 16);
+          const int tile = r >> 6, rl = r & 63;
+#pragma unroll
+          for (int hh = 0; hh < 2; ++hh) { const int head = (lane >> 3) + 8 * hh;
+              *(u32x4*)(ktp + ((size_t)head * NTILE + tile) * KT_BYTES + kt_off(rl, 16 + (lane & 7))) = kv8; }
+          LDS_WAIT(); }
     }
 }
 
@@ -546,35 +589,56 @@
     PK4(p0, 0, pa0); PK4(p0, 8, pa1); PK4(p1, 0, pa2); PK4(p1, 8, pa3);
 #undef PK4
 }
-template <int KB>
+template <int KB, bool NOLDS = false>
 __device__ __forceinline__ void qkt(f32x16& p0, f32x16& p1, LAS const char* K_lds, int r32, int hi, const bf16x8* qr) {
     p0 = f32x16{}; p1 = f32x16{};
+    if (NOLDS) {
+#pragma unroll
+        for (int d0 = 0; d0 < 12; ++d0) { p0 = __builtin_amdgcn_mfma_f32_32x32x16_bf16(qr[(d0 + 1) % 12], qr[d0], p0, 0, 0, 0); p1 = __builtin_amdgcn_mfma_f32_32x32x16_bf16(qr[(d0 + 2) % 12], qr[d0], p1, 0, 0, 0); }
+        return; }
     LAS const char* kb[4];
 #pragma unroll
     for (int dd = 0; dd < 4; ++dd) kb[dd] = K_lds + KB * SHM_K + k_off(r32, dd * 2 + hi);
-#pragma unroll
-    for (int d0 = 0; d0 < 12; ++d0) { LAS const char* a = kb[d0 & 3] + (d0 >> 2) * 128;
-        const bf16x8 b0 = *reinterpret_cast<LAS const bf16x8*>(a);
-        const bf16x8 b1 = *reinterpret_cast<LAS const bf16x8*>(a + 32 * 384);
-        p0 = __builtin_amdgcn_mfma_f32_32x32x16_bf16(b0, qr[d0], p0, 0, 0, 0);
-        p1 = __builtin_amdgcn_mfma_f32_32x32x16_bf16(b1, qr[d0], p1, 0, 0, 0); }
-}
-template <int VB>
+    bf16x8 ka[3], kbb[3];
+#define KRD(slot, d0) do { LAS const char* a_ = kb[(d0) & 3] + ((d0) >> 2) * 128; ka[slot] = *reinterpret_cast<LAS const bf16x8*>(a_); kbb[slot] = *reinterpret_cast<LAS const bf16x8*>(a_ + 32 * 384); } while (0)
+    KRD(0, 0); KRD(1, 1);
+#pragma unroll
+    for (int d0 = 0; d0 < 12; ++d0) {
+        if (d0 + 2 < 12) KRD((d0 + 2) % 3, d0 + 2);
+        p0 = __builtin_amdgcn_mfma_f32_32x32x16_bf16(ka[d0 % 3], qr[d0], p0, 0, 0, 0);
+        p1 = __builtin_amdgcn_mfma_f32_32x32x16_bf16(kbb[d0 % 3], qr[d0], p1, 0, 0, 0);
+        __builtin_amdgcn_sched_group_barrier(0x100, 2, 0);
+        __builtin_amdgcn_sched_group_barrier(0x008, 2, 0);
+    }
+#undef KRD
+}
+template <int VB, bool NOLDS = false>
 __device__ __forceinline__ void pv_tile(f32x16* o, unsigned vb0, bf16x8 pa0, bf16x8 pa1, bf16x8 pa2, bf16x8 pa3) {
+    if (NOLDS) {
+#pragma unroll
+        for (int d0 = 0; d0 < 4; ++d0) { o[d0] = __builtin_amdgcn_mfma_f32_32x32x16_bf16(pa0, pa1, o[d0], 0, 0, 0); o[d0] = __builtin_amdgcn_mfma_f32_32x32x16_bf16(pa1, pa2, o[d0], 0, 0, 0); o[d0] = __builtin_amdgcn_mfma_f32_32x32x16_bf16(pa2, pa3, o[d0], 0, 0, 0); o[d0] = __builtin_amdgcn_mfma_f32_32x32x16_bf16(pa3, pa0, o[d0], 0, 0, 0); }
+        return; }
 #define TRRD(dst, off) asm volatile("ds_read_b64_tr_b16 %0, %1 offset:%2" : "=&v"(dst) : "v"(vb0), "i"(off) : "memory")
-#define PV_D0(d0) do { s16x4 l0, l1, l2, l3, h0, h1, h2, h3; constexpr int b_ = VB * SHM_V + v_rd_off(d0, 0, 0); \
-        TRRD(l0, b_); TRRD(h0, b_ + 2048); TRRD(l1, b_ + 4096); TRRD(h1, b_ + 6144); TRRD(l2, b_ + 8192); TRRD(h2, b_ + 10240); TRRD(l3, b_ + 12288); TRRD(h3, b_ + 14336); \
-        asm volatile("s_waitcnt lgkmcnt(0)" ::: "memory"); SBAR();   \
-        o[d0] = __builtin_amdgcn_mfma_f32_32x32x16_bf16(pa0, (bf16x8){l0[0], l0[1], l0[2], l0[3], h0[0], h0[1], h0[2], h0[3]}, o[d0], 0, 0, 0);   \
-        o[d0] = __builtin_amdgcn_mfma_f32_32x32x16_bf16(pa1, (bf16x8){l1[0], l1[1], l1[2], l1[3], h1[0], h1[1], h1[2], h1[3]}, o[d0], 0, 0, 0);   \
-        o[d0] = __builtin_amdgcn_mfma_f32_32x32x16_bf16(pa2, (bf16x8){l2[0], l2[1], l2[2], l2[3], h2[0], h2[1], h2[2], h2[3]}, o[d0], 0, 0, 0);   \
-        o[d0] = __builtin_amdgcn_mfma_f32_32x32x16_bf16(pa3, (bf16x8){l3[0], l3[1], l3[2], l3[3], h3[0], h3[1], h3[2], h3[3]}, o[d0], 0, 0, 0); } while (0)
-    PV_D0(0); PV_D0(1); PV_D0(2); PV_D0(3);
-#undef PV_D0
+#define PV_RD(S, d0) do { constexpr int b_ = VB * SHM_V + v_rd_off(d0, 0, 0); \
+        TRRD(S##l0, b_); TRRD(S##h0, b_ + 2048); TRRD(S##l1, b_ + 4096); TRRD(S##h1, b_ + 6144); TRRD(S##l2, b_ + 8192); TRRD(S##h2, b_ + 10240); TRRD(S##l3, b_ + 12288); TRRD(S##h3, b_ + 14336); } while (0)
+#define PV_MM(S, d0) do { \
+        o[d0] = __builtin_amdgcn_mfma_f32_32x32x16_bf16(pa0, (bf16x8){S##l0[0], S##l0[1], S##l0[2], S##l0[3], S##h0[0], S##h0[1], S##h0[2], S##h0[3]}, o[d0], 0, 0, 0);   \
+        o[d0] = __builtin_amdgcn_mfma_f32_32x32x16_bf16(pa1, (bf16x8){S##l1[0], S##l1[1], S##l1[2], S##l1[3], S##h1[0], S##h1[1], S##h1[2], S##h1[3]}, o[d0], 0, 0, 0);   \
+        o[d0] = __builtin_amdgcn_mfma_f32_32x32x16_bf16(pa2, (bf16x8){S##l2[0], S##l2[1], S##l2[2], S##l2[3], S##h2[0], S##h2[1], S##h2[2], S##h2[3]}, o[d0], 0, 0, 0);   \
+        o[d0] = __builtin_amdgcn_mfma_f32_32x32x16_bf16(pa3, (bf16x8){S##l3[0], S##l3[1], S##l3[2], S##l3[3], S##h3[0], S##h3[1], S##h3[2], S##h3[3]}, o[d0], 0, 0, 0); } while (0)
+    s16x4 Al0, Al1, Al2, Al3, Ah0, Ah1, Ah2, Ah3, Bl0, Bl1, Bl2, Bl3, Bh0, Bh1, Bh2, Bh3;
+    PV_RD(A, 0);
+    PV_RD(B, 1); asm volatile("s_waitcnt lgkmcnt(8)" ::: "memory"); SBAR(); PV_MM(A, 0); SBAR();
+    PV_RD(A, 2); asm volatile("s_waitcnt lgkmcnt(8)" ::: "memory"); SBAR(); PV_MM(B, 1); SBAR();
+    PV_RD(B, 3); asm volatile("s_waitcnt lgkmcnt(8)" ::: "memory"); SBAR(); PV_MM(A, 2); SBAR();
+    asm volatile("s_waitcnt lgkmcnt(0)" ::: "memory"); SBAR(); PV_MM(B, 3);
+#undef PV_RD
+#undef PV_MM
 #undef TRRD
 }
 
-__device__ __forceinline__ void attn_unit(LAS char* lds, int head, int qb, const bf16_t* qf, const bf16_t* kvf, const bf16_t* krr,
+template <int ABL>
+__device__ __forceinline__ void attn_unit(LAS char* lds, int head, int qb, const bf16_t* qf, const unsigned char* kt, const unsigned char* vt,
                                           const float* cosT, const float* sinT, bf16_t* hcat) {
     const int tid = opaque(threadIdx.x), wid = __builtin_amdgcn_readfirstlane(tid >> 6), lane = tid & 63, r32 = lane & 31, hi = lane >> 5;
     const int row_w0 = qb * 256 + wid * 32, qrow = row_w0 + r32;
@@ -599,34 +663,29 @@
       } }
     const int NT = 4 * qb + 1;
     float m_reg = -1e30f, l_reg = 0; f32x16 o[4] = {};
-    const int krow = tid >> 3, kc8 = tid & 7;
-    const int kwr = krow * 384 + ((kc8 ^ ((krow >> 1) & 7)) << 4);
-    const int sr = tid >> 4, sc = (tid & 15) * 8;
-    const int vst0 = v_st(sr, sc), vst1 = v_st(32 + sr, sc);
     const unsigned vb0 = (unsigned)(uintptr_t)V_lds + (unsigned)v_rd_base(lane);
-    bf16x8 sk[3], sv[2];
-#define LOADT(t) do { const int kb_ = (3 + (t)) * KVBLK; const bf16_t* kp_ = kvf + (size_t)(kb_ + krow) * NKVF + head * 256 + kc8 * 8; \
-        sk[0] = *(const bf16x8*)kp_; sk[1] = *(const bf16x8*)(kp_ + 64); sk[2] = *(const bf16x8*)(krr + (size_t)(kb_ + krow) * 64 + kc8 * 8); \
-        sv[0] = *(const bf16x8*)(kvf + (size_t)(kb_ + sr) * NKVF + head * 256 + 128 + sc); sv[1] = *(const bf16x8*)(kvf + (size_t)(kb_ + 32 + sr) * NKVF + head * 256 + 128 + sc); } while (0)
-#define WRITET(bf) do { _Pragma("unroll") for (int i = 0; i < 3; ++i) *(LAS bf16x8*)(K_lds + (bf) * SHM_K + kwr + 128 * i) = sk[i]; \
-        *(LAS bf16x8*)(V_lds + (bf) * SHM_V + vst0) = sv[0]; *(LAS bf16x8*)(V_lds + (bf) * SHM_V + vst1) = sv[1]; } while (0)
+    const unsigned char* ktb = kt + ((size_t)head * NTILE + 3) * KT_BYTES + wid * 1024 + lane * 16;
+    const unsigned char* vtb = vt + ((size_t)head * NTILE + 3) * VT_BYTES + wid * 1024 + lane * 16;
+#define DMAT(t, bf) do { const unsigned char* ks_ = ktb + (size_t)(t) * KT_BYTES; const unsigned char* vs_ = vtb + (size_t)(t) * VT_BYTES; \
+        _Pragma("unroll") for (int i = 0; i < 3; ++i) __builtin_amdgcn_global_load_lds((const unsigned*)(ks_ + i * 8192), (LAS unsigned*)(K_lds + (bf) * SHM_K + wid * 1024 + i * 8192), 16, 0, 0); \
+        _Pragma("unroll") for (int i = 0; i < 2; ++i) __builtin_amdgcn_global_load_lds((const unsigned*)(vs_ + i * 8192), (LAS unsigned*)(V_lds + (bf) * SHM_V + wid * 1024 + i * 8192), 16, 0, 0); } while (0)
 #define RESC(a) do { if (__any((a) < 1.f)) { if (hi == 0) al_l[r32] = (a); asm volatile("s_waitcnt lgkmcnt(0)" ::: "memory");              \
                      _Pragma("unroll") for (int d_ = 0; d_ < 4; ++d_) _Pragma("unroll") for (int r = 0; r < 16; ++r) o[d_][r] *= al_l[crow(r, hi)]; } } while (0)
 #define STEP(t, BUF) do { \
-        if ((t) + 1 < NT) LOADT((t) + 1); \
+        if (ABL != 1 && (t) + 1 < NT) DMAT((t) + 1, (BUF) ^ 1); \
         f32x16 p0, p1; float mn, alpha; bf16x8 pa0, pa1, pa2, pa3; \
-        qkt<BUF>(p0, p1, K_lds, r32, hi, qr); \
+        if (ABL != 4) qkt<BUF, ABL == 5 || ABL == 7>(p0, p1, K_lds, r32, hi, qr); else { p0 = f32x16{}; p1 = f32x16{}; asm volatile("" : "+v"(p0), "+v"(p1)); } \
         { const int kb_ = (3 + (t)) * KVBLK; \
           if (kb_ + KVBLK - 1 > row_w0 || kb_ < RFIRST) { const float NEG = -__builtin_inff(); \
             _Pragma("unroll") for (int r = 0; r < 16; ++r) { const int key0 = kb_ + crow(r, hi); \
                 if (key0 > qrow || key0 < RFIRST) p0[r] = NEG; if (key0 + 32 > qrow || key0 + 32 < RFIRST) p1[r] = NEG; } } } \
-        partialSM(p0, p1, m_reg, mn, alpha); \
+        if (ABL != 2) partialSM(p0, p1, m_reg, mn, alpha); else { alpha = 1.f; asm volatile("" : "+v"(p0), "+v"(p1)); } \
         RESC(alpha); \
-        finishSM(p0, p1, alpha, l_reg, pa0, pa1, pa2, pa3); SBAR(); \
-        pv_tile<BUF>(o, vb0, pa0, pa1, pa2, pa3); \
-        if ((t) + 1 < NT) WRITET((BUF) ^ 1); \
+        if (ABL != 2) finishSM(p0, p1, alpha, l_reg, pa0, pa1, pa2, pa3); else { u32x4 w0 = {cvt_pk_bf16(p0[0], p0[1]), cvt_pk_bf16(p0[2], p0[3]), cvt_pk_bf16(p0[4], p0[5]), cvt_pk_bf16(p0[6], p0[7])}; pa0 = *reinterpret_cast<bf16x8*>(&w0); pa1 = pa0; pa2 = pa0; pa3 = pa0; l_reg += p1[0]; } SBAR(); \
+        if (ABL != 3) pv_tile<BUF, ABL == 6 || ABL == 7>(o, vb0, pa0, pa1, pa2, pa3); else { asm volatile("" :: "v"(pa0), "v"(pa1), "v"(pa2), "v"(pa3)); } \
+        asm volatile("s_waitcnt vmcnt(0)" ::: "memory"); \
         __syncthreads(); } while (0)
-    LOADT(0); WRITET(0); __syncthreads();
+    DMAT(0, 0); asm volatile("s_waitcnt vmcnt(0)" ::: "memory"); __syncthreads();
     for (int t = 0; t < NT; t += 2) {
         STEP(t, 0);
         if (t + 1 < NT) STEP(t + 1, 1);
@@ -641,8 +700,7 @@
 #pragma unroll
         for (int d0 = 0; d0 < 4; ++d0) { const float v = o[d0][r] * rli[r]; const float vn = __shfl_xor(v, 1);
             if ((r32 & 1) == 0 && row_w0 + orow >= RFIRST) *(unsigned*)(Ow + (size_t)orow * DM + d0 * 32 + r32) = cvt_pk_bf16(v, vn); } }
-#undef LOADT
-#undef WRITET
+#undef DMAT
 #undef RESC
 #undef STEP
 }
@@ -894,11 +952,14 @@
 #ifndef DUP_MASK
 #define DUP_MASK 0
 #endif
+#ifndef ABL_ATT
+#define ABL_ATT 0
+#endif
 #define NREP(t) ((((DUP_MASK) >> (t)) & 1) ? 2 : 1)
 #define IN(k) (lo <= (k) && (k) < hi)
 #define BOTH(k) (IN(k) && IN((k) + 1))
 
-    float* hres = (float*)(ws + WS_HRES); bf16_t* u = (bf16_t*)(ws + WS_U); bf16_t* z = (bf16_t*)(ws + WS_Z);
+    bf16_t* hres = (bf16_t*)(ws + WS_HRES); bf16_t* u = (bf16_t*)(ws + WS_U); bf16_t* z = (bf16_t*)(ws + WS_Z);
     bf16_t* qc = (bf16_t*)(ws + WS_QC); bf16_t* kc = (bf16_t*)(ws + WS_KC); bf16_t* cqn = (bf16_t*)(ws + WS_CQN); bf16_t* ckvn = (bf16_t*)(ws + WS_CKVN);
     bf16_t* krr = (bf16_t*)(ws + WS_KRR); bf16_t* qf = (bf16_t*)(ws + WS_QF); bf16_t* kvf = (bf16_t*)(ws + WS_KVF); float* hm = (float*)(ws + WS_HM);
     bf16_t* hcat = (bf16_t*)(ws + WS_HCAT); bf16_t* mix = z; bf16_t* act = z; bf16_t* yb = kvf;
@@ -916,18 +977,22 @@
             if (BOTH(pb + 0)) GRID_BAR();
         } }
         if (PHON(2) && IN(pb + 1)) { for (int rep = 0; rep < NREP(2); ++rep) {
-            p_prep(z, P.in[4] + (size_t)l * 4 * 2048, P.in[5] + l * 8, P.in[7] + (size_t)l * QL, P.in[9] + (size_t)l * KVL, cosT, sinT, qc, kc, li, lf, cqn, ckvn, krr, gw, NGW, lane);
+            p_prep(z, P.in[4] + (size_t)l * 4 * 2048, P.in[5] + l * 8, P.in[7] + (size_t)l * QL, P.in[9] + (size_t)l * KVL, cosT, sinT, qc, kc, li, lf, cqn, ckvn, ws + WS_KT, lds + wave * 128, gw, NGW, lane);
             if (BOTH(pb + 1)) GRID_BAR();
         } }
         if (PHON(3) && IN(pb + 2)) { for (int rep = 0; rep < NREP(3); ++rep) {
-#pragma unroll 1
-            for (int gi = 0; gi < 2; ++gi) {
-                const int Kg = gi ? KVL : QL, Ng = gi ? NKVF : NQF; const bf16_t* Ag = gi ? ckvn : cqn; bf16_t* Og = gi ? kvf : qf;
-                pg8::Gemm g{Ag + (size_t)256 * Kg, w_ptr(ws, l, gi ? 2 : 1), SEQ, Ng, Kg, Kg, Kg};
-                pg8::StaticOrder S; S.init(SEQ, Ng, G, bx);
-                pg8::EpiBf16 E{Og + (size_t)256 * Ng, Ng}; pg8::gemm_phase<pg8::EpiBf16>(lds, g, S, E);
+            {
+                pg8::Gemm g{cqn + (size_t)256 * QL, w_ptr(ws, l, 1), SEQ, NQF, QL, QL, QL}; pg8::StaticOrder S; S.init(SEQ, NQF, G, bx);
+                pg8::EpiBf16 E{qf + (size_t)256 * NQF, NQF}; pg8::gemm_phase<pg8::EpiBf16>(lds, g, S, E);
                 __syncthreads();
-                thin_gemm16(lds, Ag + (size_t)RFIRST * Kg, Kg, w_ptr(ws, l, gi ? 2 : 1), Kg, Kg, Ng, Og + (size_t)RFIRST * Ng, Ng, bx, G);
+                thin_gemm16(lds, cqn + (size_t)RFIRST * QL, QL, w_ptr(ws, l, 1), QL, QL, NQF, ThinStoreRow{qf + (size_t)RFIRST * NQF, NQF}, bx, G);
+                __syncthreads();
+            }
+            {
+                pg8::Gemm g{ckvn + (size_t)256 * KVL, w_ptr(ws, l, 2), SEQ, NKVF, KVL, KVL, KVL}; pg8::StaticOrder S; S.init(SEQ, NKVF, G, bx);
+                pg8::EpiKV E{ws + WS_KT, ws + WS_VT, 256}; pg8::gemm_phase<pg8::EpiKV>(lds, g, S, E);
+                __syncthreads();
+                thin_gemm16(lds, ckvn + (size_t)RFIRST * KVL, KVL, w_ptr(ws, l, 2), KVL, KVL, NKVF, ThinStoreKV{ws + WS_KT, ws + WS_VT}, bx, G);
                 __syncthreads();
             }
             if (BOTH(pb + 2)) GRID_BAR();
@@ -936,15 +1001,27 @@
             unsigned* qhead = ctl + CW_Q + 64 * l + 1024 * rep;
             constexpr int NUNITS = 48 + 64 + NQB * 16;
             unsigned* p1cnt = ctl + CW_P1 + 64 * l + 1024 * rep; float* cst = (float*)(ws + WS_CST); float* nst = (float*)(ws + WS_NST);
+            unsigned* qatt = ctl + CW_QA + (l * 8) * 64 + 8192 * rep;
+            const int myx = (int)(xb_xcc_id() & 7u);
+            int ml_done = 0, tries = 0;
             for (;;) {
                 __syncthreads();
-                if (tid == 0) MISC[0] = __hip_atomic_fetch_add(qhead, 1u, __ATOMIC_RELAXED, __HIP_MEMORY_SCOPE_AGENT);
+                if (tid == 0) {
+                    int got = -1;
+                    if (!ml_done) { const unsigned v_ = __hip_atomic_fetch_add(qhead, 1u, __ATOMIC_RELAXED, __HIP_MEMORY_SCOPE_AGENT); if (v_ < 112u) got = (int)v_; else ml_done = 1; }
+                    while (got < 0 && tries < 8) { const int x_ = (myx + tries) & 7;
+                        const unsigned j_ = __hip_atomic_fetch_add(qatt + x_ * 64, 1u, __ATOMIC_RELAXED, __HIP_MEMORY_SCOPE_AGENT);
+                        if (j_ < 130u) got = 112 + x_ * 130 + (int)j_; else ++tries; }
+                    MISC[0] = (unsigned)got;
+                }
                 __syncthreads();
                 const int un = (int)MISC[0];
-                if (un >= NUNITS) break;
-                if (un < 112) { if (!PHON(16) && !(rep == 1 && PHON(18))) { const int so = un < 48, v_ = so ? un : un - 48;
+                if (un < 0) break;
+                if (un < 112) { if (!PHON(16) && !(rep == 1 && PHON(18)) && !(ABL_ATT != 0 && NREP(4) == 2 && rep == 0)) { const int so = un < 48, v_ = so ? un : un - 48;
                     mls::mlstm_unit(lds, (v_ & 15) >> 2, v_ & 3, v_ >> 4, so, qc, kc, z, li, lf, hm, cst, nst, p1cnt, ctl + CW_BAR + XB_TMO); } }
-                else if (!PHON(17) && !(rep == 1 && PHON(19))) { const int i = un - 112; att::attn_unit((LAS char*)lds, i & 15, (NQB - 1) - (i >> 4), qf, kvf, krr, cosT, sinT, hcat); }
+                else if (!PHON(17) && !(rep == 1 && PHON(19))) { const int v_ = un - 112, x_ = v_ / 130, j_ = v_ - x_ * 130; const int head = 2 * x_ + (j_ & 1), qb = (NQB - 1) - (j_ >> 1);
+                    if (ABL_ATT != 0 && NREP(4) == 2 && rep == 0) att::attn_unit<ABL_ATT>((LAS char*)lds, head, qb, qf, ws + WS_KT, ws + WS_VT, cosT, sinT, hcat); else
+                    att::attn_unit<0>((LAS char*)lds, head, qb, qf, ws + WS_KT, ws + WS_VT, cosT, sinT, hcat); }
             }
             if (BOTH(pb + 3)) GRID_BAR();
         } }
@@ -956,13 +1033,13 @@
             pg8::Gemm g{hcat + (size_t)256 * DM, w_ptr(ws, l, 3), SEQ, DM, DM, DM, DM}; pg8::StaticOrder S; S.init(SEQ, DM, G, bx);
             pg8::EpiBf16 E{mix + (size_t)256 * DM, DM}; pg8::gemm_phase<pg8::EpiBf16>(lds, g, S, E);
             __syncthreads();
-            thin_gemm16(lds, hcat + (size_t)RFIRST * DM, DM, w_ptr(ws, l, 3), DM, DM, DM, mix + (size_t)RFIRST * DM, DM, bx, G);
+            thin_gemm16(lds, hcat + (size_t)RFIRST * DM, DM, w_ptr(ws, l, 3), DM, DM, DM, ThinStoreRow{mix + (size_t)RFIRST * DM, DM}, bx, G);
             if (BOTH(pb + 5)) GRID_BAR();
         } }
-        if (PHON(7) && IN(pb + 6)) {
-            p_resnorm(mix, hres, P.in[12] + (size_t)l * DM, P.in[13] + (size_t)l * DM, u, nullptr, gw, NGW, lane);
+        if (PHON(7) && IN(pb + 6)) { for (int rep = 0; rep < NREP(7); ++rep) {
+            p_resnorm(mix, hres, rep ? (bf16_t*)(ws + WS_END) : hres, P.in[12] + (size_t)l * DM, P.in[13] + (size_t)l * DM, rep ? (bf16_t*)(ws + WS_END + (size_t)R * DM * 4) : u, nullptr, gw, NGW, lane);
             if (BOTH(pb + 6)) GRID_BAR();
-        }
+        } }
         if (PHON(8) && IN(pb + 7)) { for (int rep = 0; rep < NREP(8); ++rep) {
             pg8::Gemm g{u, w_ptr(ws, l, 4), R, NGU, DM, DM, DM}; pg8::StaticOrder S; S.init(R, NGU, G, bx);
             pg8::EpiSwiGLU E{act, DFF}; pg8::gemm_phase<pg8::EpiSwiGLU>(lds, g, S, E);
@@ -972,12 +1049,12 @@
             pg8::Gemm g{act + (size_t)256 * DFF, w_ptr(ws, l, 5), SEQ, DM, DFF, DFF, DFF}; pg8::StaticOrder S; S.init(SEQ, DM, G, bx);
             pg8::EpiBf16 E{yb + (size_t)256 * DM, DM}; pg8::gemm_phase<pg8::EpiBf16>(lds, g, S, E);
             __syncthreads();
-            thin_gemm16(lds, act + (size_t)RFIRST * DFF, DFF, w_ptr(ws, l, 5), DFF, DFF, DM, yb + (size_t)RFIRST * DM, DM, bx, G);
+            thin_gemm16(lds, act + (size_t)RFIRST * DFF, DFF, w_ptr(ws, l, 5), DFF, DFF, DM, ThinStoreRow{yb + (size_t)RFIRST * DM, DM}, bx, G);
             if (BOTH(pb + 8)) GRID_BAR();
         } }
         if (PHON(10) && IN(pb + 9)) {
-            if (l == 0) p_resnorm(yb, hres, P.in[16], P.in[2] + DM, u, nullptr, gw, NGW, lane);
-            else p_resnorm(yb, hres, P.in[16] + DM, nullptr, nullptr, P.out, gw, NGW, lane);
+            if (l == 0) p_resnorm(yb, hres, hres, P.in[16], P.in[2] + DM, u, nullptr, gw, NGW, lane);
+            else p_resnorm(yb, hres, hres, P.in[16] + DM, nullptr, nullptr, P.out, gw, NGW, lane);
             if (BOTH(pb + 9)) GRID_BAR();
         }
     }
```

After: 15.09 ms. 1.03x faster.
